# Kernel optimization log

Hardware: AMD Instinct MI355X
Metric: run time of the kernel (lower is better)

The kernel has to match this reference:

```python
"""One inference step of a hybrid decoder trunk (parallel head groups: S5 diagonal SSM + HGRN2 gated linear recurrence, dense SwiGLU FFN).

Inputs:
  x_prompt      (BATCH, SEQ, D_MODEL)       new sequences, positions 0..SEQ-1
  x_sample      (DEC_BATCH, DEC_SEQ, D_MODEL) new tokens of running sequences at positions PAST_LEN..PAST_LEN+DEC_SEQ-1
  state_s5_re   (DEPTH, DEC_BATCH, S5_GROUPS, S5_STATE)  real part of S5 complex state
  state_s5_im   (DEPTH, DEC_BATCH, S5_GROUPS, S5_STATE)  imaginary part of S5 complex state
  state_hgrn    (DEPTH, DEC_BATCH, HG_HEADS, HG_HEAD_DIM, HG_HEAD_DIM)  HGRN2 matrix state
  + weights (leading DEPTH axis where per-layer; lb_param shared across layers)
Output tuple:
  (y_prompt (BATCH, SEQ, D_MODEL), y_sample (DEC_BATCH, DEC_SEQ, D_MODEL),
   s5_re_prompt (DEPTH, BATCH, S5_GROUPS, S5_STATE), s5_im_prompt (same), hgrn_prompt (DEPTH, BATCH, HG_HEADS, HG_HEAD_DIM, HG_HEAD_DIM),
   s5_re_sample (DEPTH, DEC_BATCH, S5_GROUPS, S5_STATE), s5_im_sample (same), hgrn_sample (DEPTH, DEC_BATCH, HG_HEADS, HG_HEAD_DIM, HG_HEAD_DIM))
"""
import math
import jax, jax.numpy as jnp
from jax import lax

D_MODEL = 1024
BATCH = 8
SEQ = 2048
DEPTH = 1
DEC_BATCH = 128
DEC_SEQ = 8

MIX_WIDTH = D_MODEL
S5_WIDTH = MIX_WIDTH // 2
S5_GROUP = 16
S5_GROUPS = S5_WIDTH // S5_GROUP
S5_STATE = 64
HG_WIDTH = MIX_WIDTH - S5_WIDTH
HG_HEAD_DIM = 128
HG_HEADS = HG_WIDTH // HG_HEAD_DIM
HG_CHUNK = 64
IN_COLS = S5_WIDTH + 4 * HG_WIDTH
D_FF = ((-(-8 * D_MODEL // 3) + 255) // 256) * 256
EPS = 1e-6
DT_MIN = 1e-3
DT_MAX = 1e-1


def rmsnorm(x, g):
    xf = x.astype(jnp.float32)
    r = xf * lax.rsqrt(jnp.mean(xf * xf, axis=-1, keepdims=True) + EPS)
    return (r * g.astype(jnp.float32)).astype(x.dtype)


def s5_discretize(a_re, a_im, log_dt, b_re, b_im):
    """Zero-order hold: Abar = exp(A dt), Bbar = (Abar - 1)/A * B (complex, as re/im pairs)."""
    f32 = jnp.float32
    a_re = a_re.astype(f32); a_im = a_im.astype(f32)
    dt = jnp.exp(log_dt.astype(f32))[:, None]
    mag = jnp.exp(a_re * dt)
    ab_re = mag * jnp.cos(a_im * dt)
    ab_im = mag * jnp.sin(a_im * dt)
    den = a_re * a_re + a_im * a_im
    nr = ab_re - 1.0
    ni = ab_im
    f_re = (nr * a_re + ni * a_im) / den
    f_im = (ni * a_re - nr * a_im) / den
    b_re = b_re.astype(f32); b_im = b_im.astype(f32)
    bb_re = f_re[..., None] * b_re - f_im[..., None] * b_im
    bb_im = f_re[..., None] * b_im + f_im[..., None] * b_re
    return ab_re, ab_im, bb_re, bb_im


def s5_combine(e1, e2):
    a1r, a1i, b1r, b1i = e1
    a2r, a2i, b2r, b2i = e2
    return (a2r * a1r - a2i * a1i,
            a2r * a1i + a2i * a1r,
            a2r * b1r - a2i * b1i + b2r,
            a2r * b1i + a2i * b1r + b2i)


def s5_mixer(u, h0_re, h0_im, a_re, a_im, log_dt, b_re, b_im, c_re, c_im, d_skip, w_glu):
    """u: (B, T, S5_WIDTH); h0: (B, G, N). Returns GLU output and final complex state."""
    f32 = jnp.float32
    B_, T, _ = u.shape
    ab_re, ab_im, bb_re, bb_im = s5_discretize(a_re, a_im, log_dt, b_re, b_im)
    uf = u.astype(f32)
    ug = uf.reshape(B_, T, S5_GROUPS, S5_GROUP)
    bu_re = jnp.einsum('btgc,gnc->btgn', ug, bb_re)
    bu_im = jnp.einsum('btgc,gnc->btgn', ug, bb_im)
    h0_re = h0_re.astype(f32); h0_im = h0_im.astype(f32)
    bu_re = bu_re.at[:, 0].add(ab_re * h0_re - ab_im * h0_im)
    bu_im = bu_im.at[:, 0].add(ab_re * h0_im + ab_im * h0_re)
    a_r = jnp.broadcast_to(ab_re, bu_re.shape)
    a_i = jnp.broadcast_to(ab_im, bu_im.shape)
    _, _, h_re, h_im = lax.associative_scan(s5_combine, (a_r, a_i, bu_re, bu_im), axis=1)
    y = (jnp.einsum('btgn,gcn->btgc', h_re, c_re.astype(f32))
         - jnp.einsum('btgn,gcn->btgc', h_im, c_im.astype(f32)))
    y = y.reshape(B_, T, S5_WIDTH) + d_skip.astype(f32) * uf
    g = jax.nn.gelu(y)
    out = g * jax.nn.sigmoid(g @ w_glu.astype(f32))
    return out.astype(u.dtype), h_re[:, -1], h_im[:, -1]


def hgrn2_mixer(q, fz, iv, og, lb, s0, g_norm):
    """q, fz, iv, og: (B, T, HG_WIDTH); lb: (HG_WIDTH,); s0: (B, H, dk, dv).
    f = lb + (1-lb) sigmoid(fz); S_t = diag(f_t) S_{t-1} + (1-f_t) outer i_t; o_t = S_t^T q_t."""
    f32 = jnp.float32
    B_, T, _ = q.shape
    f = lb + (1.0 - lb) * jax.nn.sigmoid(fz.astype(f32))
    log_f = jnp.log(f)
    k = 1.0 - f
    chunk = math.gcd(HG_CHUNK, T)
    n_chunks = T // chunk

    def to_chunks(t):
        t = t.astype(f32).reshape(B_, n_chunks, chunk, HG_HEADS, HG_HEAD_DIM)
        return t.transpose(1, 0, 3, 2, 4)

    qc, kc, vc, lc = (to_chunks(t) for t in (q, k, iv, log_f))
    causal = jnp.tril(jnp.ones((chunk, chunk), dtype=bool))[:, :, None]

    def step(S, xs):
        qb, kb, vb, lfb = xs
        G = jnp.cumsum(lfb, axis=-2)
        diff = G[..., :, None, :] - G[..., None, :, :]
        decay = jnp.where(causal, jnp.exp(jnp.where(causal, diff, 0.0)), 0.0)
        att = jnp.einsum('bhtk,bhsk,bhtsk->bhts', qb, kb, decay)
        o = (jnp.einsum('bhts,bhsv->bhtv', att, vb)
             + jnp.einsum('bhtk,bhkv->bhtv', qb * jnp.exp(G), S))
        g_last = G[..., -1:, :]
        S_new = (jnp.exp(g_last[..., 0, :])[..., None] * S
                 + jnp.einsum('bhsk,bhsv->bhkv', kb * jnp.exp(g_last - G), vb))
        return S_new, o

    S_last, o = lax.scan(step, s0.astype(f32), (qc, kc, vc, lc))
    o = o.transpose(1, 0, 3, 2, 4).reshape(B_, T, HG_HEADS, HG_HEAD_DIM)
    o = o * lax.rsqrt(jnp.mean(o * o, axis=-1, keepdims=True) + EPS) * g_norm.astype(f32)
    gate = jax.nn.silu(og.astype(f32)).reshape(B_, T, HG_HEADS, HG_HEAD_DIM)
    o = (o * gate).reshape(B_, T, HG_WIDTH)
    return o.astype(q.dtype), S_last


def trunk(x, st_re, st_im, st_hg, lb_param, norm_mix, w_in, s5_a_re, s5_a_im, s5_log_dt,
          s5_b_re, s5_b_im, s5_c_re, s5_c_im, s5_d, s5_w_glu, hg_norm, w_out,
          norm_ffn, w_gate, w_up, w_down, norm_final):
    lb_all = jnp.cumsum(jax.nn.softmax(lb_param.astype(jnp.float32), axis=0), axis=0)
    new_re, new_im, new_hg = [], [], []
    for l in range(DEPTH):
        h = rmsnorm(x, norm_mix[l])
        proj = h @ w_in[l]
        u = proj[..., :S5_WIDTH]
        q = proj[..., S5_WIDTH:S5_WIDTH + HG_WIDTH]
        fz = proj[..., S5_WIDTH + HG_WIDTH:S5_WIDTH + 2 * HG_WIDTH]
        iv = proj[..., S5_WIDTH + 2 * HG_WIDTH:S5_WIDTH + 3 * HG_WIDTH]
        og = proj[..., S5_WIDTH + 3 * HG_WIDTH:]
        y5, h_re, h_im = s5_mixer(u, st_re[l], st_im[l], s5_a_re[l], s5_a_im[l], s5_log_dt[l],
                                  s5_b_re[l], s5_b_im[l], s5_c_re[l], s5_c_im[l], s5_d[l], s5_w_glu[l])
        yh, S_hg = hgrn2_mixer(q, fz, iv, og, lb_all[l], st_hg[l], hg_norm[l])
        x = x + jnp.concatenate([y5, yh], axis=-1) @ w_out[l]
        h2 = rmsnorm(x, norm_ffn[l])
        x = x + (jax.nn.silu(h2 @ w_gate[l]) * (h2 @ w_up[l])) @ w_down[l]
        new_re.append(h_re); new_im.append(h_im); new_hg.append(S_hg)
    y = rmsnorm(x, norm_final)
    return y, jnp.stack(new_re), jnp.stack(new_im), jnp.stack(new_hg)


def setup_inputs(seed: int = 0) -> dict:
    key = jax.random.key(seed)
    ks = jax.random.split(key, 32)
    f32 = jnp.float32
    nrm = lambda k, s, sc: jax.random.normal(k, s, f32) * sc
    n_idx = jnp.arange(S5_STATE, dtype=f32)
    a_re = -0.5 * jnp.exp(nrm(ks[5], (DEPTH, S5_GROUPS, S5_STATE), 0.02))
    a_im = jnp.pi * n_idx + nrm(ks[6], (DEPTH, S5_GROUPS, S5_STATE), 0.01)
    log_dt = jax.random.uniform(ks[7], (DEPTH, S5_GROUPS), f32, math.log(DT_MIN), math.log(DT_MAX))
    return {
        "x_prompt": nrm(ks[0], (BATCH, SEQ, D_MODEL), 1.0),
        "x_sample": nrm(ks[1], (DEC_BATCH, DEC_SEQ, D_MODEL), 1.0),
        "state_s5_re": nrm(ks[2], (DEPTH, DEC_BATCH, S5_GROUPS, S5_STATE), 0.5),
        "state_s5_im": nrm(ks[3], (DEPTH, DEC_BATCH, S5_GROUPS, S5_STATE), 0.5),
        "state_hgrn": nrm(ks[4], (DEPTH, DEC_BATCH, HG_HEADS, HG_HEAD_DIM, HG_HEAD_DIM), 0.5),
        "lb_param": nrm(ks[8], (DEPTH + 1, HG_WIDTH), 0.5),
        "norm_mix": 1.0 + nrm(ks[9], (DEPTH, D_MODEL), 0.02),
        "w_in": nrm(ks[10], (DEPTH, D_MODEL, IN_COLS), D_MODEL ** -0.5),
        "s5_a_re": a_re,
        "s5_a_im": a_im,
        "s5_log_dt": log_dt,
        "s5_b_re": nrm(ks[11], (DEPTH, S5_GROUPS, S5_STATE, S5_GROUP), (2 * S5_GROUP) ** -0.5),
        "s5_b_im": nrm(ks[12], (DEPTH, S5_GROUPS, S5_STATE, S5_GROUP), (2 * S5_GROUP) ** -0.5),
        "s5_c_re": nrm(ks[13], (DEPTH, S5_GROUPS, S5_GROUP, S5_STATE), (2 * S5_STATE) ** -0.5),
        "s5_c_im": nrm(ks[14], (DEPTH, S5_GROUPS, S5_GROUP, S5_STATE), (2 * S5_STATE) ** -0.5),
        "s5_d": nrm(ks[15], (DEPTH, S5_WIDTH), 1.0),
        "s5_w_glu": nrm(ks[16], (DEPTH, S5_WIDTH, S5_WIDTH), S5_WIDTH ** -0.5),
        "hg_norm": 1.0 + nrm(ks[17], (DEPTH, HG_HEAD_DIM), 0.02),
        "w_out": nrm(ks[18], (DEPTH, MIX_WIDTH, D_MODEL), MIX_WIDTH ** -0.5),
        "norm_ffn": 1.0 + nrm(ks[19], (DEPTH, D_MODEL), 0.02),
        "w_gate": nrm(ks[20], (DEPTH, D_MODEL, D_FF), D_MODEL ** -0.5),
        "w_up": nrm(ks[21], (DEPTH, D_MODEL, D_FF), D_MODEL ** -0.5),
        "w_down": nrm(ks[22], (DEPTH, D_FF, D_MODEL), D_FF ** -0.5),
        "norm_final": 1.0 + nrm(ks[23], (D_MODEL,), 0.02),
    }


def reference(x_prompt, x_sample, state_s5_re, state_s5_im, state_hgrn, lb_param, norm_mix, w_in,
              s5_a_re, s5_a_im, s5_log_dt, s5_b_re, s5_b_im, s5_c_re, s5_c_im, s5_d, s5_w_glu,
              hg_norm, w_out, norm_ffn, w_gate, w_up, w_down, norm_final):
    f32 = jnp.float32
    bp = x_prompt.shape[0]
    zero_re = jnp.zeros((DEPTH, bp, S5_GROUPS, S5_STATE), f32)
    zero_hg = jnp.zeros((DEPTH, bp, HG_HEADS, HG_HEAD_DIM, HG_HEAD_DIM), f32)
    y_prompt, p_re, p_im, p_hg = trunk(
        x_prompt, zero_re, zero_re, zero_hg, lb_param, norm_mix, w_in, s5_a_re, s5_a_im, s5_log_dt,
        s5_b_re, s5_b_im, s5_c_re, s5_c_im, s5_d, s5_w_glu, hg_norm, w_out,
        norm_ffn, w_gate, w_up, w_down, norm_final)
    y_sample, s_re, s_im, s_hg = trunk(
        x_sample, state_s5_re, state_s5_im, state_hgrn, lb_param, norm_mix, w_in, s5_a_re, s5_a_im,
        s5_log_dt, s5_b_re, s5_b_im, s5_c_re, s5_c_im, s5_d, s5_w_glu, hg_norm, w_out,
        norm_ffn, w_gate, w_up, w_down, norm_final)
    return (y_prompt, y_sample, p_re, p_im, p_hg, s_re, s_im, s_hg)
```

## Files before the change

kernel.hip:

```cpp
#include <hip/hip_runtime.h>
#include <hip/hip_cooperative_groups.h>
#include <cstdio>
#include <cstdint>
namespace cg = cooperative_groups;
#define MK_N_LAUNCHES 1
namespace pg8 {
#define PG8_LAS __attribute__((address_space(3)))
typedef unsigned short bf16_t;
typedef short bf16x8 __attribute__((ext_vector_type(8)));
typedef float f32x4 __attribute__((ext_vector_type(4)));
typedef unsigned u32x4 __attribute__((ext_vector_type(4)));
constexpr int BM = 256, BK = 64, HALF = 128, HTB = HALF * BK * 2  , STAGE_BYTES = 8 * HTB, NXCD = 8, WGM = 8;

__host__ __device__ __forceinline__ int lds_byte(int r, int c) { const int st = (r >> 4) * 2 + (c >> 5), rr = r & 15, cc = c & 31, ob = rr * 64 + cc * 2; return st * 1024 + (ob ^ (((ob >> 9) & 1) << 5)); }
__host__ __device__ __forceinline__ void stage_rc(int b, int& R, int& C) { const int st = b / 1024, sb = b % 1024, swz = sb ^ (((sb >> 9) & 1) << 5); R = (st >> 1) * 16 + swz / 64; C = (st & 1) * 32 + (swz % 64) / 2; }
__host__ __device__ __forceinline__ int perm32(int rho) { const int n = rho >> 4, i = rho & 15; return 8 * (i >> 2) + 4 * n + (i & 3); }

struct Unit { int pm, pn; };
struct Gemm { const bf16_t* A; const bf16_t* Bt; int M, N, K; };

struct StaticOrder {
    int nM, nN, nwg, G, c;
    __host__ __device__ void init(int M, int N, int G_, int c_) { nM = M / BM; nN = N / BM; nwg = nM * nN; G = G_; c = c_; }
    __host__ __device__ bool next(int i, Unit& u) const {
        const long L = (long)i * G + c; if (L >= nwg) return false;
        int wgid = (int)L; { const int q = nwg / NXCD, r = nwg % NXCD, xcd = wgid % NXCD, off = wgid / NXCD; wgid = (xcd < r ? xcd * (q + 1) : r * (q + 1) + (xcd - r) * q) + off; }
        const int nig = WGM * nN, gid = wgid / nig, fm = gid * WGM, gsz = (nM - fm) < WGM ? (nM - fm) : WGM;
        u.pm = fm + ((wgid % nig) % gsz); u.pn = (wgid % nig) / gsz; return true;
    }
    __device__ __forceinline__ void a_ready(const Unit&) const {}
    __device__ __forceinline__ void done(const Unit&) const {}
};

__device__ __forceinline__ unsigned cvt_pk_bf16(float lo, float hi) { unsigned r; asm volatile("v_cvt_pk_bf16_f32 %0, %1, %2" : "=v"(r) : "v"(lo), "v"(hi)); return r; }
template <class Epi, class Sched, bool ALIGN_EPI = false, bool SP2 = false, bool AGM = false  >
__device__ __forceinline__ void gemm_phase(PG8_LAS unsigned char* lds, const Gemm g, const Sched& S, const Epi& E) {
    const int tid = threadIdx.x, wid = __builtin_amdgcn_readfirstlane(tid >> 6), lane = tid & 63, wr = wid >> 2, wc = wid & 3, fr = lane & 15, fq = lane >> 4;
    const int K = g.K, nt = K / BK;
    unsigned voffA[2], voffB[2];
#pragma unroll
    for (int i = 0; i < 2; ++i) { int R, C; stage_rc(tid * 16 + i * 8192, R, C); const int Rb = Epi::PERM ? ((R & ~31) + perm32(R & 31)) : R;
        voffA[i] = AGM ? (unsigned)((((C >> 4) * g.M + R) * 16 + (C & 15)) * 2) : (unsigned)(R * K + C) * 2u; voffB[i] = (unsigned)(Rb * K + C) * 2u; }
    const size_t kstep = (size_t)(BK * 2);
    const size_t hstep = (size_t)HALF * K * 2;
    const size_t tstep = 2 * hstep;
    const size_t kstepA = AGM ? (size_t)4 * g.M * 32 : kstep, hstepA = AGM ? (size_t)HALF * 32 : hstep, tstepA = 2 * hstepA;
    const unsigned ldsw = (unsigned)wid * 1024u;
    const int aoff = lds_byte(wr * 64 + fr, fq * 8), boff = lds_byte(wc * 32 + fr, fq * 8);
#define PG8_SA(b, h) (((b) * 2 + (h)) * HTB)
#define PG8_SB(b, h) ((4 + (b) * 2 + (h)) * HTB)
#define PG8_STAGE(bufoff, gbase, voff) do { _Pragma("unroll") for (int _i = 0; _i < 2; ++_i) \
        __builtin_amdgcn_global_load_lds((const unsigned*)((const char*)(gbase) + (voff)[_i]), (PG8_LAS unsigned*)(lds + (bufoff) + ldsw + _i * 8192), 16, 0, 0); } while (0)
#define PG8_LDA(dst, b, h) do { _Pragma("unroll") for (int m = 0; m < 4; ++m) _Pragma("unroll") for (int k = 0; k < 2; ++k) dst[m][k] = *(const PG8_LAS bf16x8*)(lds + PG8_SA(b, h) + aoff + m * 2048 + k * 1024); } while (0)
#define PG8_LDB(dst, b, h) do { _Pragma("unroll") for (int n = 0; n < 2; ++n) _Pragma("unroll") for (int k = 0; k < 2; ++k) dst[n][k] = *(const PG8_LAS bf16x8*)(lds + PG8_SB(b, h) + boff + n * 2048 + k * 1024); } while (0)
#define PG8_MMA(ai, bj, At, Bt) do { __builtin_amdgcn_s_setprio(1); _Pragma("unroll") for (int m = 0; m < 4; ++m) _Pragma("unroll") for (int n = 0; n < 2; ++n) _Pragma("unroll") for (int k = 0; k < 2; ++k) \
        acc[ai][bj][m][n] = __builtin_amdgcn_mfma_f32_16x16x32_bf16(Bt[n][k], At[m][k], acc[ai][bj][m][n], 0, 0, 0); __builtin_amdgcn_s_setprio(0); } while (0)
#define PG8_WAIT_V(n) asm volatile("s_waitcnt vmcnt(" #n ")" ::: "memory")
#define PG8_WAIT_L(n) asm volatile("s_waitcnt lgkmcnt(" #n ")" ::: "memory")
#define PG8_BAR __builtin_amdgcn_s_barrier()
#define PG8_SCHED __builtin_amdgcn_sched_barrier(0)
    Unit cur, nxt; int ui = 0;
    if (!S.next(0, cur)) return;
    f32x4 acc[2][2][4][2];
#pragma unroll
    for (int a = 0; a < 2; ++a)
#pragma unroll
        for (int b = 0; b < 2; ++b)
#pragma unroll
            for (int m = 0; m < 4; ++m)
#pragma unroll
                for (int n = 0; n < 2; ++n) acc[a][b][m][n] = (f32x4){0.f, 0.f, 0.f, 0.f};
    bf16x8 At[4][2], B0[2][2], B1[2][2];
    const char* cA = (const char*)g.A + (size_t)cur.pm * tstepA; const char* cB = (const char*)g.Bt + (size_t)cur.pn * tstep;
    S.a_ready(cur);
    if constexpr (SP2) {
        PG8_STAGE(PG8_SB(0, 0), cB, voffB); PG8_STAGE(PG8_SB(0, 1), cB + hstep, voffB); PG8_STAGE(PG8_SA(0, 0), cA, voffA); PG8_STAGE(PG8_SA(0, 1), cA + hstepA, voffA);
        if (wr == 1) PG8_BAR;
        PG8_WAIT_V(2); PG8_BAR;
        PG8_STAGE(PG8_SB(1, 0), cB + kstep, voffB); PG8_STAGE(PG8_SA(1, 0), cA + kstepA, voffA); PG8_STAGE(PG8_SB(1, 1), cB + hstep + kstep, voffB);
        PG8_WAIT_V(6); PG8_BAR;
    } else {
        PG8_STAGE(PG8_SB(0, 0), cB, voffB); PG8_STAGE(PG8_SA(0, 0), cA, voffA); PG8_STAGE(PG8_SB(0, 1), cB + hstep, voffB); PG8_STAGE(PG8_SA(0, 1), cA + hstepA, voffA);
        if (wr == 1) PG8_BAR;
        PG8_WAIT_V(4); PG8_BAR;
        PG8_STAGE(PG8_SB(1, 0), cB + kstep, voffB); PG8_STAGE(PG8_SA(1, 0), cA + kstepA, voffA); PG8_STAGE(PG8_SB(1, 1), cB + hstep + kstep, voffB);
        PG8_WAIT_V(6); PG8_BAR;
    }
    for (;;) {
        const bool has_next = S.next(ui + 1, nxt);
        const char* nA = has_next ? (const char*)g.A + (size_t)nxt.pm * tstepA : cA; const char* nB = has_next ? (const char*)g.Bt + (size_t)nxt.pn * tstep : cB;
        for (int t = 0; t < nt; t += 2) {
            const bool last = (t == nt - 2);
            const char* a1 = cA + (size_t)(t + 1) * kstepA;
            const char* a2 = last ? nA : cA + (size_t)(t + 2) * kstepA; const char* b2 = last ? nB : cB + (size_t)(t + 2) * kstep;
            const char* a3 = a2 + kstepA; const char* b3 = b2 + kstep;
            if (last && has_next) S.a_ready(nxt);
            if constexpr (SP2) {
            PG8_LDB(B0, 0, 0); PG8_LDB(B1, 0, 1); PG8_SCHED; PG8_LDA(At, 0, 0); PG8_STAGE(PG8_SA(1, 1), a1 + hstepA, voffA);
            PG8_WAIT_V(8); PG8_WAIT_L(0); PG8_BAR; PG8_MMA(0, 0, At, B0); PG8_MMA(0, 1, At, B1); PG8_BAR; PG8_SCHED;
            PG8_LDA(At, 0, 1); PG8_STAGE(PG8_SB(0, 0), b2, voffB); PG8_STAGE(PG8_SB(0, 1), b2 + hstep, voffB); PG8_STAGE(PG8_SA(0, 0), a2, voffA);
            PG8_WAIT_V(8); PG8_WAIT_L(0); PG8_BAR; PG8_MMA(1, 0, At, B0); PG8_MMA(1, 1, At, B1); PG8_BAR; PG8_SCHED;
            PG8_LDB(B0, 1, 0); PG8_LDB(B1, 1, 1); PG8_SCHED; PG8_LDA(At, 1, 0); PG8_STAGE(PG8_SA(0, 1), a2 + hstepA, voffA);
            PG8_WAIT_V(8); PG8_WAIT_L(0); PG8_BAR; PG8_MMA(0, 0, At, B0); PG8_MMA(0, 1, At, B1); PG8_BAR; PG8_SCHED;
            PG8_LDA(At, 1, 1); PG8_STAGE(PG8_SB(1, 0), b3, voffB); PG8_STAGE(PG8_SB(1, 1), b3 + hstep, voffB); PG8_STAGE(PG8_SA(1, 0), a3, voffA);
            PG8_WAIT_V(8); PG8_WAIT_L(0); PG8_BAR; PG8_MMA(1, 0, At, B0); PG8_MMA(1, 1, At, B1); PG8_BAR; PG8_SCHED;
            } else {
            PG8_LDB(B0, 0, 0); PG8_SCHED; PG8_LDA(At, 0, 0); PG8_STAGE(PG8_SA(1, 1), a1 + hstepA, voffA);
            PG8_WAIT_L(8); PG8_BAR; PG8_WAIT_L(0); PG8_MMA(0, 0, At, B0); PG8_BAR; PG8_SCHED;
            PG8_LDB(B1, 0, 1); PG8_STAGE(PG8_SB(0, 0), b2, voffB);
            PG8_BAR; PG8_WAIT_L(0); PG8_MMA(0, 1, At, B1); PG8_BAR;
            PG8_LDA(At, 0, 1); PG8_STAGE(PG8_SA(0, 0), a2, voffA);
            PG8_BAR; PG8_WAIT_L(0); PG8_MMA(1, 0, At, B0); PG8_BAR; PG8_SCHED;
            PG8_STAGE(PG8_SB(0, 1), b2 + hstep, voffB);
            PG8_WAIT_V(6); PG8_BAR; PG8_MMA(1, 1, At, B1); PG8_BAR;
            PG8_LDB(B0, 1, 0); PG8_SCHED; PG8_LDA(At, 1, 0); PG8_STAGE(PG8_SA(0, 1), a2 + hstepA, voffA);
            PG8_WAIT_L(8); PG8_BAR; PG8_WAIT_L(0); PG8_MMA(0, 0, At, B0); PG8_BAR; PG8_SCHED;
            PG8_LDB(B1, 1, 1); PG8_STAGE(PG8_SB(1, 0), b3, voffB);
            PG8_BAR; PG8_WAIT_L(0); PG8_MMA(0, 1, At, B1); PG8_BAR;
            PG8_LDA(At, 1, 1); PG8_STAGE(PG8_SA(1, 0), a3, voffA);
            PG8_BAR; PG8_WAIT_L(0); PG8_MMA(1, 0, At, B0); PG8_BAR; PG8_SCHED;
            PG8_STAGE(PG8_SB(1, 1), b3 + hstep, voffB);
            PG8_WAIT_V(6); PG8_BAR; PG8_MMA(1, 1, At, B1); PG8_BAR;
            }
        }
        if constexpr (ALIGN_EPI) { if (wr == 0) PG8_BAR; }
        if constexpr (!Epi::AFTER_DRAIN) { E(acc, cur, wr, wc, fr, fq); S.done(cur); }
        if (!has_next) break;
#pragma unroll
        for (int a = 0; a < 2; ++a)
#pragma unroll
            for (int b = 0; b < 2; ++b)
#pragma unroll
                for (int m = 0; m < 4; ++m)
#pragma unroll
                    for (int n = 0; n < 2; ++n) acc[a][b][m][n] = (f32x4){0.f, 0.f, 0.f, 0.f};
        cur = nxt; cA = nA; cB = nB; ++ui;
        if constexpr (ALIGN_EPI) { if (wr == 1) PG8_BAR; }
    }
    PG8_WAIT_V(0);
    if constexpr (!ALIGN_EPI) { if (wr == 0) PG8_BAR; }
    PG8_BAR;
    if constexpr (Epi::AFTER_DRAIN) { E.fused(acc, cur, wr, wc, fr, fq, lds, wid, lane); S.done(cur); }
#undef PG8_SA
#undef PG8_SB
#undef PG8_STAGE
#undef PG8_LDA
#undef PG8_LDB
#undef PG8_MMA
#undef PG8_WAIT_V
#undef PG8_WAIT_L
#undef PG8_BAR
#undef PG8_SCHED
}
}

#ifndef S5_SIMPLE
#define S5_SIMPLE 0
#endif
#ifndef HG_SIMPLE
#define HG_SIMPLE 0
#endif
#ifndef REP0
#define REP0 1
#define REP1 1
#define REP2 1
#define REP3 1
#define REP4 1
#define REP6 1
#endif
#ifndef REP_S5
#define REP_S5 1
#endif
#ifndef REP_HGA
#define REP_HGA 1
#endif
#ifndef REP_HGC
#define REP_HGC 1
#endif
#ifndef MK_N_LAUNCHES
#define MK_N_LAUNCHES 1
#endif
constexpr int DM = 1024, PB_B = 8, PB_T = 2048, SB_B = 128, SB_T = 8;
constexpr int MP = PB_B * PB_T, MS = SB_B * SB_T, MTOK = MP + MS;
constexpr int S5W = 512, S5G = 32, S5C = 16, S5N = 64;
constexpr int HGW = 512, HD = 128, HH = 4;
constexpr int INC = 2560, DFF = 2816;
constexpr float EPS = 1e-6f;
constexpr int NPH = 8;
constexpr size_t O_Y = 0, O_PRE = (size_t)MTOK * DM, O_PIM = O_PRE + 16384, O_PHG = O_PIM + 16384, O_SRE = O_PHG + 524288, O_SIM = O_SRE + 262144, O_SHG = O_SIM + 262144;
constexpr size_t MiB = 1u << 20;
constexpr size_t WS_CTL = 0, WS_WIN = 2 * MiB, WS_WGLU = 7 * MiB, WS_WOUT = 8 * MiB, WS_WGU = 10 * MiB, WS_WD = 21 * MiB;
constexpr size_t WS_XN = 27 * MiB, WS_PB = 61 * MiB, WS_FZ = 129 * MiB, WS_ACT = 61 * MiB, WS_GY = 163 * MiB, WS_OH = 180 * MiB, WS_MIX = 197 * MiB, WS_END = 234 * MiB;
constexpr int PBW = 2048;
constexpr int LDS_BYTES = 147456;
constexpr int NWAVES = 8;
constexpr int CW_SS1 = 16384, CW_SS2 = 36864, CW_CNT = 57344, CW_CNTS = 61440;

#define GAS __attribute__((address_space(1)))
#define LAS __attribute__((address_space(3)))
typedef unsigned short bf16;
typedef unsigned v4u __attribute__((ext_vector_type(4)));
typedef unsigned v2u __attribute__((ext_vector_type(2)));
typedef float f32x4 __attribute__((ext_vector_type(4)));
#define LDS_WAIT() asm volatile("s_waitcnt lgkmcnt(0)" ::: "memory")
__device__ __forceinline__ unsigned f2bf(float f) { unsigned u = __builtin_bit_cast(unsigned, f); return (u + 0x7fffu + ((u >> 16) & 1u)) >> 16; }
__device__ __forceinline__ unsigned pk2(float lo, float hi) { return f2bf(lo) | (f2bf(hi) << 16); }
__device__ __forceinline__ float bf2f(unsigned short h) { return __builtin_bit_cast(float, (unsigned)h << 16); }
__device__ __forceinline__ float bflo(unsigned w) { return __builtin_bit_cast(float, w << 16); }
__device__ __forceinline__ float bfhi(unsigned w) { return __builtin_bit_cast(float, w & 0xffff0000u); }
__device__ __forceinline__ float sigmoidf_(float x) { return 1.0f / (1.0f + __expf(-x)); }
__device__ __forceinline__ float siluf_(float x) { return x / (1.0f + __expf(-x)); }
__device__ __forceinline__ float gelu_tanh(float x) { const float z = 1.5957691216057308f * (x + 0.044715f * x * x * x); return x / (1.0f + __expf(-z)); }
__device__ __forceinline__ float wave_sum(float v) {
#pragma unroll
    for (int o = 1; o < 64; o <<= 1) v += __shfl_xor(v, o);
    return v;
}

struct Args { const float* in[24]; float* out; unsigned char* ws; int ph_lo, ph_hi; };

struct Frame {
    LAS unsigned char* lds;
    int tid, lane, wave, G, bid;
    const float* in[24];
    float* out; unsigned char* ws;
};
__device__ __forceinline__ const float* xrow(const Frame& F, int m) { return m < MP ? F.in[0] + (size_t)m * DM : F.in[1] + (size_t)(m - MP) * DM; }

__device__ __forceinline__ void transpose_item(const float* W, int ldw, bf16* WT, int K, int k0, int sn0, int dn0, LAS float* scr, int lane) {
#pragma unroll 8
    for (int i = 0; i < 32; ++i) { const int kk = 2 * i + (lane >> 5); scr[kk * 33 + (lane & 31)] = W[(size_t)(k0 + kk) * ldw + sn0 + (lane & 31)]; }
    LDS_WAIT(); asm volatile("" ::: "memory");
    const int c = lane & 7;
#pragma unroll
    for (int j = 0; j < 4; ++j) { const int n = (lane >> 3) + 8 * j; const LAS float* s = scr + (8 * c) * 33 + n;
        v4u o; o.x = pk2(s[0 * 33], s[1 * 33]); o.y = pk2(s[2 * 33], s[3 * 33]); o.z = pk2(s[4 * 33], s[5 * 33]); o.w = pk2(s[6 * 33], s[7 * 33]);
        *(GAS v4u*)(WT + (size_t)(dn0 + n) * K + k0 + 8 * c) = o; }
    LDS_WAIT(); asm volatile("" ::: "memory");
}
__device__ __forceinline__ void rms_row_bf16(const float* xr_, const float* gain, bf16* orow, int lane) {
    const GAS f32x4* xr = (const GAS f32x4*)xr_ + lane;
    f32x4 v[4]; float s = 0.f;
#pragma unroll
    for (int j = 0; j < 4; ++j) { v[j] = xr[64 * j]; s += (v[j].x * v[j].x + v[j].y * v[j].y) + (v[j].z * v[j].z + v[j].w * v[j].w); }
    const float rstd = 1.0f / sqrtf(wave_sum(s) * (1.0f / DM) + EPS);
    GAS v2u* o8 = (GAS v2u*)orow + lane;
#pragma unroll
    for (int j = 0; j < 4; ++j) { const f32x4 g = ((const GAS f32x4*)gain)[lane + 64 * j]; v2u w; w.x = pk2(v[j].x * rstd * g.x, v[j].y * rstd * g.y); w.y = pk2(v[j].z * rstd * g.z, v[j].w * rstd * g.w); o8[64 * j] = w; }
}

__device__ __forceinline__ void s5_tables_item(Frame& F, int item);
__device__ __forceinline__ void p0_prologue(Frame& F) {
    for (int it = F.bid; it < 256; it += F.G) s5_tables_item(F, it);
    LAS float* scr = (LAS float*)(F.lds + F.wave * 16384);
    const int gw = F.bid * NWAVES + F.wave, NGW = F.G * NWAVES;
    bf16* WinT = (bf16*)(F.ws + WS_WIN); bf16* WgluT = (bf16*)(F.ws + WS_WGLU); bf16* WoutT = (bf16*)(F.ws + WS_WOUT); bf16* WguT = (bf16*)(F.ws + WS_WGU); bf16* WdT = (bf16*)(F.ws + WS_WD);
    constexpr int I_IN = (DM / 64) * (INC / 32), I_GLU = (S5W / 64) * (S5W / 32), I_OUT = (DM / 64) * (DM / 32), I_G = (DM / 64) * (DFF / 32), I_D = (DFF / 64) * (DM / 32);
    constexpr int NITEMS = I_IN + I_GLU + I_OUT + 2 * I_G + I_D;
    for (int it = gw; it < NITEMS; it += NGW) {
        int r = it;
        if (r < I_IN) { const int nblk = INC / 32, kb = r / nblk, nb = r % nblk, sn0 = nb * 32; const int seg = sn0 / 512, off = sn0 % 512;
            const int dseg = seg == 0 ? 0 : seg == 1 ? 1 : seg == 2 ? 4 : seg == 3 ? 2 : 3;
            transpose_item(F.in[7], INC, WinT, DM, kb * 64, sn0, dseg * 512 + off, scr, F.lane); continue; } r -= I_IN;
        if (r < I_GLU) { const int nblk = S5W / 32, kb = r / nblk, nb = r % nblk; transpose_item(F.in[16], S5W, WgluT, S5W, kb * 64, nb * 32, nb * 32, scr, F.lane); continue; } r -= I_GLU;
        if (r < I_OUT) { const int nblk = DM / 32, kb = r / nblk, nb = r % nblk; transpose_item(F.in[18], DM, WoutT, DM, kb * 64, nb * 32, nb * 32, scr, F.lane); continue; } r -= I_OUT;
        if (r < I_G) { const int nblk = DFF / 32, kb = r / nblk, nb = r % nblk, sn0 = nb * 32; transpose_item(F.in[20], DFF, WguT, DM, kb * 64, sn0, 256 * (sn0 / 128) + (sn0 % 128), scr, F.lane); continue; } r -= I_G;
        if (r < I_G) { const int nblk = DFF / 32, kb = r / nblk, nb = r % nblk, sn0 = nb * 32; transpose_item(F.in[21], DFF, WguT, DM, kb * 64, sn0, 256 * (sn0 / 128) + 128 + (sn0 % 128), scr, F.lane); continue; } r -= I_G;
        { const int nblk = DM / 32, kb = r / nblk, nb = r % nblk; transpose_item(F.in[22], DM, WdT, DFF, kb * 64, nb * 32, nb * 32, scr, F.lane); }
    }
    bf16* XN = (bf16*)(F.ws + WS_XN);
    for (int m = gw; m < MTOK; m += NGW) rms_row_bf16(xrow(F, m), F.in[6], XN + (size_t)m * DM, F.lane);
}

using pg8::Unit; using pg8::u32x4; using pg8::cvt_pk_bf16; using pg8::BM; using pg8::HALF;
struct EpiIn {
    static constexpr bool PERM = true, AFTER_DRAIN = false;
    bf16* PB; float* FZ; bf16* U5;
    __device__ __forceinline__ void operator()(const pg8::f32x4 (&acc)[2][2][4][2], const Unit& u, int wr, int wc, int fr, int fq) const {
        const int row0 = u.pm * BM + wr * 64 + fr;
        if (u.pn < 2) { const int col0 = u.pn * BM + wc * 32 + 8 * fq;
#pragma unroll
            for (int ai = 0; ai < 2; ++ai)
#pragma unroll
                for (int m = 0; m < 4; ++m) { const size_t r = (size_t)(row0 + ai * HALF + m * 16);
#pragma unroll
                    for (int bj = 0; bj < 2; ++bj) { const int col = col0 + bj * HALF; const pg8::f32x4 v0 = acc[ai][bj][m][0], v1 = acc[ai][bj][m][1]; u32x4 w; w.x = cvt_pk_bf16(v0[0], v0[1]); w.y = cvt_pk_bf16(v0[2], v0[3]); w.z = cvt_pk_bf16(v1[0], v1[1]); w.w = cvt_pk_bf16(v1[2], v1[3]);
                        *(u32x4*)(U5 + ((size_t)(col >> 4) * MTOK + r) * 16 + (col & 15)) = w; } }
        } else if (u.pn < 8) { const int col0 = u.pn * BM + wc * 32 + 8 * fq;
#pragma unroll
            for (int ai = 0; ai < 2; ++ai)
#pragma unroll
                for (int m = 0; m < 4; ++m) { bf16* rowp = PB + (size_t)(row0 + ai * HALF + m * 16) * PBW + col0;
#pragma unroll
                    for (int bj = 0; bj < 2; ++bj) { const pg8::f32x4 v0 = acc[ai][bj][m][0], v1 = acc[ai][bj][m][1]; u32x4 w; w.x = cvt_pk_bf16(v0[0], v0[1]); w.y = cvt_pk_bf16(v0[2], v0[3]); w.z = cvt_pk_bf16(v1[0], v1[1]); w.w = cvt_pk_bf16(v1[2], v1[3]);
                        *(u32x4*)(rowp + bj * HALF) = w; } }
        } else { const int col0 = (u.pn - 8) * BM + wc * 32 + 8 * fq;
#pragma unroll
            for (int ai = 0; ai < 2; ++ai)
#pragma unroll
                for (int m = 0; m < 4; ++m) { float* rowp = FZ + (size_t)(row0 + ai * HALF + m * 16) * 512 + col0;
#pragma unroll
                    for (int bj = 0; bj < 2; ++bj)
#pragma unroll
                        for (int n = 0; n < 2; ++n) *(pg8::f32x4*)(rowp + bj * HALF + 4 * n) = acc[ai][bj][m][n]; }
        }
    }
};
struct EpiGlu {
    static constexpr bool PERM = true, AFTER_DRAIN = false;
    const bf16* GY; bf16* MIX;
    __device__ __forceinline__ void operator()(const pg8::f32x4 (&acc)[2][2][4][2], const Unit& u, int wr, int wc, int fr, int fq) const {
        const int row0 = u.pm * BM + wr * 64 + fr, col0 = u.pn * BM + wc * 32 + 8 * fq;
#pragma unroll
        for (int ai = 0; ai < 2; ++ai)
#pragma unroll
            for (int m = 0; m < 4; ++m) { const size_t r = (size_t)(row0 + ai * HALF + m * 16);
#pragma unroll
                for (int bj = 0; bj < 2; ++bj) { const int col = col0 + bj * HALF; const u32x4 g = *(const u32x4*)(GY + ((size_t)(col >> 4) * MTOK + r) * 16 + (col & 15)); const pg8::f32x4 v0 = acc[ai][bj][m][0], v1 = acc[ai][bj][m][1];
                    u32x4 w; w.x = cvt_pk_bf16(bflo(g.x) * sigmoidf_(v0[0]), bfhi(g.x) * sigmoidf_(v0[1])); w.y = cvt_pk_bf16(bflo(g.y) * sigmoidf_(v0[2]), bfhi(g.y) * sigmoidf_(v0[3]));
                    w.z = cvt_pk_bf16(bflo(g.z) * sigmoidf_(v1[0]), bfhi(g.z) * sigmoidf_(v1[1])); w.w = cvt_pk_bf16(bflo(g.w) * sigmoidf_(v1[2]), bfhi(g.w) * sigmoidf_(v1[3]));
                    *(u32x4*)(MIX + r * DM + col0 + bj * HALF) = w; } }
    }
};
__device__ __forceinline__ float rstd_of(float ss) { return 1.0f / sqrtf(ss * (1.0f / DM) + EPS); }
__device__ __forceinline__ float atomic_read_f32(float* p) { return __hip_atomic_fetch_add(p, 0.0f, __ATOMIC_RELAXED, __HIP_MEMORY_SCOPE_AGENT); }
__device__ __forceinline__ void wait_count(unsigned* cnt, unsigned want) {
    for (unsigned sp = 0; sp < (1u << 22); ++sp) { if (__hip_atomic_load(cnt, __ATOMIC_RELAXED, __HIP_MEMORY_SCOPE_AGENT) >= want) break; __builtin_amdgcn_s_sleep(2); }
}
struct EpiOut {
    static constexpr bool PERM = true, AFTER_DRAIN = false;
    const float* xp; float* Y; bf16* XN; const float* gain; float* SS1;
    __device__ __forceinline__ void operator()(const pg8::f32x4 (&acc)[2][2][4][2], const Unit& u, int wr, int wc, int fr, int fq) const {
        const int row0 = u.pm * BM + wr * 64 + fr, col0 = u.pn * BM + wc * 32 + 8 * fq;
        pg8::f32x4 gn[2][2];
#pragma unroll
        for (int bj = 0; bj < 2; ++bj)
#pragma unroll
            for (int n = 0; n < 2; ++n) gn[bj][n] = *(const pg8::f32x4*)(gain + col0 + bj * HALF + 4 * n);
#pragma unroll
        for (int ai = 0; ai < 2; ++ai)
#pragma unroll
            for (int m = 0; m < 4; ++m) { const int row = row0 + ai * HALF + m * 16; const size_t off = (size_t)row * DM + col0; float ss = 0.f;
#pragma unroll
                for (int bj = 0; bj < 2; ++bj) { const pg8::f32x4 x0 = *(const pg8::f32x4*)(xp + off + bj * HALF) + acc[ai][bj][m][0], x1 = *(const pg8::f32x4*)(xp + off + bj * HALF + 4) + acc[ai][bj][m][1];
                    *(pg8::f32x4*)(Y + off + bj * HALF) = x0; *(pg8::f32x4*)(Y + off + bj * HALF + 4) = x1;
                    ss += (x0[0] * x0[0] + x0[1] * x0[1]) + (x0[2] * x0[2] + x0[3] * x0[3]) + (x1[0] * x1[0] + x1[1] * x1[1]) + (x1[2] * x1[2] + x1[3] * x1[3]);
                    const pg8::f32x4 h0 = x0 * gn[bj][0], h1 = x1 * gn[bj][1]; u32x4 w; w.x = cvt_pk_bf16(h0[0], h0[1]); w.y = cvt_pk_bf16(h0[2], h0[3]); w.z = cvt_pk_bf16(h1[0], h1[1]); w.w = cvt_pk_bf16(h1[2], h1[3]);
                    *(u32x4*)(XN + off + bj * HALF) = w; }
                ss += __shfl_xor(ss, 16); ss += __shfl_xor(ss, 32);
                if (fq == 0) __hip_atomic_fetch_add(SS1 + row, ss, __ATOMIC_RELAXED, __HIP_MEMORY_SCOPE_AGENT); }
    }
};
struct EpiAct {
    static constexpr bool PERM = true, AFTER_DRAIN = false;
    bf16* ACT; const float* SS1;
    __device__ __forceinline__ void operator()(const pg8::f32x4 (&acc)[2][2][4][2], const Unit& u, int wr, int wc, int fr, int fq) const {
        const int row0 = u.pm * BM + wr * 64 + fr, col0 = u.pn * HALF + wc * 32 + 8 * fq;
#pragma unroll
        for (int ai = 0; ai < 2; ++ai)
#pragma unroll
            for (int m = 0; m < 4; ++m) { const int row = row0 + ai * HALF + m * 16; const float rs = rstd_of(SS1[row]);
                const pg8::f32x4 g0 = acc[ai][0][m][0] * rs, g1 = acc[ai][0][m][1] * rs, u0 = acc[ai][1][m][0] * rs, u1 = acc[ai][1][m][1] * rs;
                u32x4 w; w.x = cvt_pk_bf16(siluf_(g0[0]) * u0[0], siluf_(g0[1]) * u0[1]); w.y = cvt_pk_bf16(siluf_(g0[2]) * u0[2], siluf_(g0[3]) * u0[3]);
                w.z = cvt_pk_bf16(siluf_(g1[0]) * u1[0], siluf_(g1[1]) * u1[1]); w.w = cvt_pk_bf16(siluf_(g1[2]) * u1[2], siluf_(g1[3]) * u1[3]);
                *(u32x4*)(ACT + (size_t)row * DFF + col0) = w; }
    }
};
struct EpiDown {
    static constexpr bool PERM = true, AFTER_DRAIN = false;
    float* Y; const float* gain; float* SS2; unsigned* cnt;
    __device__ __forceinline__ void operator()(pg8::f32x4 (&acc)[2][2][4][2], const Unit& u, int wr, int wc, int fr, int fq) const {
        const int row0 = u.pm * BM + wr * 64 + fr, col0 = u.pn * BM + wc * 32 + 8 * fq;
#pragma unroll
        for (int ai = 0; ai < 2; ++ai)
#pragma unroll
            for (int m = 0; m < 4; ++m) { const int row = row0 + ai * HALF + m * 16; const size_t off = (size_t)row * DM + col0; float ss = 0.f;
#pragma unroll
                for (int bj = 0; bj < 2; ++bj) { const pg8::f32x4 x0 = *(const pg8::f32x4*)(Y + off + bj * HALF) + acc[ai][bj][m][0], x1 = *(const pg8::f32x4*)(Y + off + bj * HALF + 4) + acc[ai][bj][m][1];
                    acc[ai][bj][m][0] = x0; acc[ai][bj][m][1] = x1;
                    ss += (x0[0] * x0[0] + x0[1] * x0[1]) + (x0[2] * x0[2] + x0[3] * x0[3]) + (x1[0] * x1[0] + x1[1] * x1[1]) + (x1[2] * x1[2] + x1[3] * x1[3]); }
                ss += __shfl_xor(ss, 16); ss += __shfl_xor(ss, 32);
                if (fq == 0) __hip_atomic_fetch_add(SS2 + row, ss, __ATOMIC_RELAXED, __HIP_MEMORY_SCOPE_AGENT); }
        asm volatile("s_waitcnt vmcnt(0)" ::: "memory");
        unsigned* c = cnt + 64 * u.pm;
        if (threadIdx.x % 64 == 0) __hip_atomic_fetch_add(c, 1u, __ATOMIC_RELAXED, __HIP_MEMORY_SCOPE_AGENT);
        wait_count(c, 32u);
        pg8::f32x4 gn[2][2];
#pragma unroll
        for (int bj = 0; bj < 2; ++bj)
#pragma unroll
            for (int n = 0; n < 2; ++n) gn[bj][n] = *(const pg8::f32x4*)(gain + col0 + bj * HALF + 4 * n);
        float rs[2][4];
#pragma unroll
        for (int ai = 0; ai < 2; ++ai)
#pragma unroll
            for (int m = 0; m < 4; ++m) { float s = 0.f; if (fq == 0) s = atomic_read_f32(SS2 + row0 + ai * HALF + m * 16); rs[ai][m] = rstd_of(__shfl(s, fr)); }
#pragma unroll
        for (int ai = 0; ai < 2; ++ai)
#pragma unroll
            for (int m = 0; m < 4; ++m) { const size_t off = (size_t)(row0 + ai * HALF + m * 16) * DM + col0;
#pragma unroll
                for (int bj = 0; bj < 2; ++bj) { *(pg8::f32x4*)(Y + off + bj * HALF) = acc[ai][bj][m][0] * rs[ai][m] * gn[bj][0]; *(pg8::f32x4*)(Y + off + bj * HALF + 4) = acc[ai][bj][m][1] * rs[ai][m] * gn[bj][1]; } }
    }
};

typedef float f32x16 __attribute__((ext_vector_type(16)));
typedef short s16x8 __attribute__((ext_vector_type(8)));
constexpr size_t WS_U5 = WS_OH, WS_T5 = 231 * MiB;
constexpr size_t T5_STRIDE = 73728, T5_VG = 32768, T5_KC = 65536;
constexpr int S5_LD = 136;
__device__ __forceinline__ void s5_tables_item(Frame& F, int item) {
    const int tid = F.tid, g = item >> 3, part = item & 7;
    LAS float* Pre = (LAS float*)F.lds; LAS float* Pim = Pre + 9 * 64; LAS float* Ff = Pim + 9 * 64;
    LAS float* Cre = Ff + 128, * Cim = Cre + 1024, * Bre = Cim + 1024, * Bim = Bre + 1024;
    if (tid < 64) { const int n = tid;
        const float a_re = F.in[8][g * S5N + n], a_im = F.in[9][g * S5N + n], dt = expf(F.in[10][g]);
        const float mag = expf(a_re * dt), ab_re = mag * cosf(a_im * dt), ab_im = mag * sinf(a_im * dt);
        const float den = a_re * a_re + a_im * a_im, nr = ab_re - 1.0f, ni = ab_im;
        Ff[n] = (nr * a_re + ni * a_im) / den; Ff[64 + n] = (ni * a_re - nr * a_im) / den;
        float pr = 1.f, pi = 0.f;
#pragma unroll
        for (int j = 0; j < 9; ++j) { Pre[j * 64 + n] = pr; Pim[j * 64 + n] = pi; const float t = pr * ab_re - pi * ab_im; pi = pr * ab_im + pi * ab_re; pr = t; }
    }
    __syncthreads();
#pragma unroll
    for (int i = 0; i < 2; ++i) { const int idx = tid + 512 * i;
        { const int c = idx >> 6, n = idx & 63; Cre[c * 64 + n] = F.in[13][(size_t)(g * 16 + c) * S5N + n]; Cim[c * 64 + n] = F.in[14][(size_t)(g * 16 + c) * S5N + n]; }
        { const int n = idx >> 4, c = idx & 15; const float br = F.in[11][(size_t)(g * S5N + n) * 16 + c], bi = F.in[12][(size_t)(g * S5N + n) * 16 + c], fr = Ff[n], fi = Ff[64 + n];
          Bre[n * 16 + c] = fr * br - fi * bi; Bim[n * 16 + c] = fr * bi + fi * br; } }
    __syncthreads();
    bf16* WG = (bf16*)(F.ws + WS_T5 + (size_t)g * T5_STRIDE); bf16* VG = (bf16*)(F.ws + WS_T5 + (size_t)g * T5_STRIDE + T5_VG); bf16* KC = (bf16*)(F.ws + WS_T5 + (size_t)g * T5_STRIDE + T5_KC);
    if (tid < 256) { const int j = part, c = tid >> 4, cp = tid & 15; float acc = 0.f;
#pragma unroll 4
        for (int n = 0; n < 64; ++n) { const float cr = Cre[c * 64 + n], ci = Cim[c * 64 + n], pr = Pre[j * 64 + n], pi = Pim[j * 64 + n];
            const float xr = cr * pr - ci * pi, xi = cr * pi + ci * pr; acc += xr * Bre[n * 16 + cp] - xi * Bim[n * 16 + cp]; }
        KC[j * 256 + tid] = (bf16)f2bf(acc);
    } else if (part == 0) KC[2048 + tid - 256] = 0;
#pragma unroll
    for (int i = 0; i < 4; ++i) { const int idx = tid + 512 * i, np = 16 * part + (idx >> 7), k = idx & 127, s = k >> 4, cp = k & 15, n = np & 63;
        const float pr = Pre[(7 - s) * 64 + n], pi = Pim[(7 - s) * 64 + n], br = Bre[n * 16 + cp], bi = Bim[n * 16 + cp];
        WG[np * 128 + k] = (bf16)f2bf(np < 64 ? pr * br - pi * bi : pr * bi + pi * br); }
#pragma unroll
    for (int i = 0; i < 4; ++i) { const int idx = tid + 512 * i, col = 16 * part + (idx >> 7), np = idx & 127, t = col >> 4, c = col & 15, n = np & 63;
        const float pr = Pre[(t + 1) * 64 + n], pi = Pim[(t + 1) * 64 + n], cr = Cre[c * 64 + n], ci = Cim[c * 64 + n];
        VG[col * 128 + np] = (bf16)f2bf(np < 64 ? cr * pr - ci * pi : -(cr * pi + ci * pr)); }
    __syncthreads();
}
constexpr int L5_WG = 0, L5_VG = 34816, L5_KC = 69632, L5_U = 74240, L5_HS = 91648, L5_HL = 109056, L5_L8 = 141824;
__device__ __forceinline__ void s5_item(Frame& F, int item) {
    const int tid = F.tid, lane = F.lane, wave = F.wave;
    const int g = item & 31, b8 = item >> 5;
    LAS bf16* WgT = (LAS bf16*)(F.lds + L5_WG); LAS bf16* VgT = (LAS bf16*)(F.lds + L5_VG); LAS bf16* Kc = (LAS bf16*)(F.lds + L5_KC);
    LAS bf16* Us = (LAS bf16*)(F.lds + L5_U); LAS bf16* HS = (LAS bf16*)(F.lds + L5_HS); LAS float* HL = (LAS float*)(F.lds + L5_HL); LAS float* L8 = (LAS float*)(F.lds + L5_L8);
    LAS bf16* YS = (LAS bf16*)(F.lds + L5_HL);
    const bf16* U5 = (const bf16*)(F.ws + WS_U5) + (size_t)g * MTOK * 16; bf16* GY = (bf16*)(F.ws + WS_GY) + (size_t)g * MTOK * 16;
    { const bf16* WG = (const bf16*)(F.ws + WS_T5 + (size_t)g * T5_STRIDE); const bf16* VG = WG + T5_VG / 2; const bf16* KC = WG + T5_KC / 2;
#pragma unroll
      for (int i = 0; i < 4; ++i) { const int p = tid + 512 * i, r = p >> 4, kg = (p & 15) * 8; *(LAS v4u*)(WgT + r * S5_LD + kg) = *(const v4u*)(WG + r * 128 + kg); *(LAS v4u*)(VgT + r * S5_LD + kg) = *(const v4u*)(VG + r * 128 + kg); }
      if (tid < 288) *(LAS v4u*)(Kc + tid * 8) = *(const v4u*)(KC + tid * 8); }
    float qr[9], qi[9];
    { const float a_re = F.in[8][g * S5N + lane], a_im = F.in[9][g * S5N + lane], dt = expf(F.in[10][g]);
      const float mag = expf(a_re * dt); float p8r = mag * cosf(a_im * dt), p8i = mag * sinf(a_im * dt);
#pragma unroll
      for (int i = 0; i < 3; ++i) { const float t = p8r * p8r - p8i * p8i; p8i = 2.0f * p8r * p8i; p8r = t; }
      qr[0] = 1.f; qi[0] = 0.f;
#pragma unroll
      for (int i = 1; i < 9; ++i) { qr[i] = qr[i - 1] * p8r - qi[i - 1] * p8i; qi[i] = qr[i - 1] * p8i + qi[i - 1] * p8r; } }
    const float dl = F.in[15][g * 16 + (lane & 15)];
    const int rb = wave >> 2, cb = wave & 3, r32 = lane & 31, hh = lane >> 5;
    float h_re = 0.f, h_im = 0.f;
    float sre[2], sim[2];
#pragma unroll
    for (int i = 0; i < 2; ++i) { const size_t idx = (size_t)((16 * b8 + 2 * wave + i) * S5G + g) * S5N + lane; sre[i] = F.in[2][idx]; sim[i] = F.in[3][idx]; }
    v4u un0, un1;
    { const v4u* src = (const v4u*)(U5 + (size_t)(b8 * PB_T) * 16); un0 = src[tid]; un1 = src[tid + 512]; }
    for (int seg = 0; seg < 5; ++seg) {
        const bool samp = (seg == 4);
        const int tok0 = samp ? MP + 128 * b8 : b8 * PB_T + seg * 512;
        { const int p0 = tid, p1 = tid + 512;
          *(LAS v4u*)(Us + (p0 >> 4) * S5_LD + ((p0 >> 1) & 7) * 16 + (p0 & 1) * 8) = un0; *(LAS v4u*)(Us + (p1 >> 4) * S5_LD + ((p1 >> 1) & 7) * 16 + (p1 & 1) * 8) = un1;
          if (seg < 3) { const v4u* src = (const v4u*)(U5 + (size_t)(b8 * PB_T + (seg + 1) * 512) * 16); un0 = src[tid]; un1 = src[tid + 512]; }
          else if (seg == 3) { const v4u* src = (const v4u*)(U5 + (size_t)(MP + 128 * b8) * 16); if (tid < 256) un0 = src[tid]; } }
        __syncthreads();
        { f32x16 acc = {};
#pragma unroll
          for (int s = 0; s < 8; ++s) { const s16x8 a = *(const LAS s16x8*)(Us + (32 * rb + r32) * S5_LD + s * 16 + 8 * hh); const s16x8 b = *(const LAS s16x8*)(WgT + (32 * cb + r32) * S5_LD + s * 16 + 8 * hh);
              acc = __builtin_amdgcn_mfma_f32_32x32x16_bf16(a, b, acc, 0, 0, 0); }
#pragma unroll
          for (int r = 0; r < 16; ++r) HL[(32 * rb + (r & 3) + 8 * (r >> 2) + 4 * hh) * 128 + 32 * cb + r32] = acc[r]; }
        __syncthreads();
        if (!samp) {
            float xr[8], xi[8], lr[9], li[9];
#pragma unroll
            for (int i = 0; i < 8; ++i) { xr[i] = HL[(8 * wave + i) * 128 + lane]; xi[i] = HL[(8 * wave + i) * 128 + 64 + lane]; }
            lr[0] = 0.f; li[0] = 0.f;
#pragma unroll
            for (int i = 0; i < 8; ++i) { lr[i + 1] = qr[1] * lr[i] - qi[1] * li[i] + xr[i]; li[i + 1] = qr[1] * li[i] + qi[1] * lr[i] + xi[i]; }
            L8[wave * 128 + lane] = lr[8]; L8[wave * 128 + 64 + lane] = li[8];
            __syncthreads();
            float cr = h_re, ci = h_im, mr = h_re, mi = h_im;
#pragma unroll
            for (int w = 0; w < 8; ++w) { const float tr = L8[w * 128 + lane], ti = L8[w * 128 + 64 + lane];
                const float nr = qr[8] * cr - qi[8] * ci + tr, ni = qr[8] * ci + qi[8] * cr + ti; cr = nr; ci = ni; if (w + 1 == wave) { mr = cr; mi = ci; } }
            h_re = cr; h_im = ci;
#pragma unroll
            for (int i = 0; i < 8; ++i) { const float sr = lr[i] + qr[i] * mr - qi[i] * mi, si = li[i] + qr[i] * mi + qi[i] * mr;
                HS[(8 * wave + i) * S5_LD + lane] = (bf16)f2bf(sr); HS[(8 * wave + i) * S5_LD + 64 + lane] = (bf16)f2bf(si); }
            if (seg == 3 && wave == 0) { F.out[O_PRE + (size_t)(b8 * S5G + g) * S5N + lane] = h_re; F.out[O_PIM + (size_t)(b8 * S5G + g) * S5N + lane] = h_im; }
        } else {
#pragma unroll
            for (int i = 0; i < 2; ++i) { const int r = 2 * wave + i; const size_t idx = (size_t)((16 * b8 + r) * S5G + g) * S5N + lane;
                HS[r * S5_LD + lane] = (bf16)f2bf(sre[i]); HS[r * S5_LD + 64 + lane] = (bf16)f2bf(sim[i]);
                F.out[O_SRE + idx] = qr[1] * sre[i] - qi[1] * sim[i] + HL[r * 128 + lane]; F.out[O_SIM + idx] = qr[1] * sim[i] + qi[1] * sre[i] + HL[r * 128 + 64 + lane]; }
        }
        __syncthreads();
        if (!(samp && rb == 1)) { f32x16 acc = {};
            const int tl = 2 * cb + ((lane >> 4) & 1), c = lane & 15;
#pragma unroll
            for (int s = 0; s < 8; ++s) if (s <= 2 * cb + 1) { const int j = tl - s, jj = j < 0 ? 8 : j;
                const s16x8 a = *(const LAS s16x8*)(Us + (32 * rb + r32) * S5_LD + s * 16 + 8 * hh); const s16x8 b = *(const LAS s16x8*)(Kc + (jj * 16 + c) * 16 + 8 * hh);
                acc = __builtin_amdgcn_mfma_f32_32x32x16_bf16(a, b, acc, 0, 0, 0); }
#pragma unroll
            for (int kb = 0; kb < 8; ++kb) { const s16x8 a = *(const LAS s16x8*)(HS + (32 * rb + r32) * S5_LD + kb * 16 + 8 * hh); const s16x8 b = *(const LAS s16x8*)(VgT + (32 * cb + r32) * S5_LD + kb * 16 + 8 * hh);
                acc = __builtin_amdgcn_mfma_f32_32x32x16_bf16(a, b, acc, 0, 0, 0); }
#pragma unroll
            for (int r = 0; r < 16; ++r) { const int row = 32 * rb + (r & 3) + 8 * (r >> 2) + 4 * hh;
                const float u = bf2f(Us[row * S5_LD + tl * 16 + c]); YS[row * 128 + 32 * cb + r32] = (bf16)f2bf(gelu_tanh(acc[r] + dl * u)); }
        }
        __syncthreads();
        { v4u* dst = (v4u*)(GY + (size_t)tok0 * 16);
          if (!samp) { dst[tid] = *(const LAS v4u*)(YS + tid * 8); dst[tid + 512] = *(const LAS v4u*)(YS + (tid + 512) * 8); }
          else if (tid < 256) dst[tid] = *(const LAS v4u*)(YS + tid * 8); }
        __syncthreads();
    }
}
typedef float f32x4v __attribute__((ext_vector_type(4)));
constexpr int HG_LDQ = 136, HG_LDT = 72;
constexpr size_t WS_DSC = WS_XN;
constexpr size_t WS_DEC = WS_CTL + 1 * MiB;
#define HG_GATES(NEEDQ) \
    float gl[16], kk[16], qq[16]; float run = 0.f; \
    _Pragma("unroll") for (int i = 0; i < 16; ++i) { const size_t tok = (size_t)(tok0 + 16 * tq + i); const float fz = FZ[tok * 512 + col]; if (NEEDQ) qq[i] = bf2f(PB[tok * PBW + 512 + col]); \
        const float sg = 1.0f / (1.0f + __expf(-fz)), f = lb + (1.0f - lb) * sg; kk[i] = 1.0f - f; run += __log2f(f); gl[i] = run; } \
    TOT[tq * 128 + ch] = run;
#define HG_VT_LOAD() \
    _Pragma("unroll") for (int i = 0; i < 2; ++i) { const int p = tid + 512 * i, vg = p >> 6, tk = p & 63; const v4u w = *(const v4u*)(PB + (size_t)(tok0 + tk) * PBW + 1024 + h * HD + vg * 8); \
        LAS bf16* d = Vt + (vg * 8) * HG_LDT + tk; d[0] = (bf16)(w.x & 0xffffu); d[HG_LDT] = (bf16)(w.x >> 16); d[2 * HG_LDT] = (bf16)(w.y & 0xffffu); d[3 * HG_LDT] = (bf16)(w.y >> 16); \
        d[4 * HG_LDT] = (bf16)(w.z & 0xffffu); d[5 * HG_LDT] = (bf16)(w.z >> 16); d[6 * HG_LDT] = (bf16)(w.w & 0xffffu); d[7 * HG_LDT] = (bf16)(w.w >> 16); }

constexpr int LA_KT = 0, LA_VT = 18432, LA_TOT = 36864;
__device__ __forceinline__ void hgA_item(Frame& F, int item) {
    const int tid = F.tid, lane = F.lane, wave = F.wave;
    const int bh = item >> 5, chunk = item & 31, b = bh >> 2, h = bh & 3, tok0 = b * PB_T + chunk * 64;
    LAS bf16* Kt = (LAS bf16*)(F.lds + LA_KT); LAS bf16* Vt = (LAS bf16*)(F.lds + LA_VT); LAS float* TOT = (LAS float*)(F.lds + LA_TOT);
    const bf16* PB = (const bf16*)(F.ws + WS_PB); const float* FZ = (const float*)(F.ws + WS_FZ);
    bf16* DSC = (bf16*)(F.ws + WS_DSC) + (size_t)item * HD * HD; float* DEC = (float*)(F.ws + WS_DEC) + (size_t)item * HD;
    const int ch = tid & 127, tq = tid >> 7, col = h * HD + ch;
    const float lb = 1.0f / (1.0f + expf(F.in[5][512 + col] - F.in[5][col]));
    HG_GATES(false)
    HG_VT_LOAD()
    __syncthreads();
    { const float t0 = TOT[ch], t1 = TOT[128 + ch], t2 = TOT[256 + ch], t3 = TOT[384 + ch];
      const float glast = (t0 + t1) + (t2 + t3), off = (tq == 0 ? 0.f : tq == 1 ? t0 : tq == 2 ? t0 + t1 : t0 + t1 + t2);
      unsigned kp[8];
#pragma unroll
      for (int i = 0; i < 16; ++i) { const unsigned kb = f2bf(kk[i] * __builtin_amdgcn_exp2f(glast - (off + gl[i]))); if (i & 1) kp[i >> 1] |= kb << 16; else kp[i >> 1] = kb; }
      LAS v4u* kd = (LAS v4u*)(Kt + ch * HG_LDT + 16 * tq); v4u a, c2; a.x = kp[0]; a.y = kp[1]; a.z = kp[2]; a.w = kp[3]; c2.x = kp[4]; c2.y = kp[5]; c2.z = kp[6]; c2.w = kp[7]; kd[0] = a; kd[1] = c2;
      if (tq == 0) DEC[ch] = __builtin_amdgcn_exp2f(glast); }
    __syncthreads();
    { const int r32 = lane & 31, hh = lane >> 5, kb = wave >> 1;
#pragma unroll
      for (int vbi = 0; vbi < 2; ++vbi) { const int vb = 2 * (wave & 1) + vbi; f32x16 acc = {};
#pragma unroll
          for (int ks = 0; ks < 4; ++ks) { const s16x8 a = *(const LAS s16x8*)(Kt + (32 * kb + r32) * HG_LDT + 16 * ks + 8 * hh); const s16x8 bb = *(const LAS s16x8*)(Vt + (32 * vb + r32) * HG_LDT + 16 * ks + 8 * hh);
              acc = __builtin_amdgcn_mfma_f32_32x32x16_bf16(a, bb, acc, 0, 0, 0); }
          bf16* dst = DSC + (size_t)(32 * vb + r32) * HD + 32 * kb + 4 * hh;
#pragma unroll
          for (int q = 0; q < 4; ++q) { v2u w; w.x = pk2(acc[4 * q], acc[4 * q + 1]); w.y = pk2(acc[4 * q + 2], acc[4 * q + 3]); *(v2u*)(dst + 8 * q) = w; } } }
    __syncthreads();
}
__device__ __forceinline__ void hg_scan(Frame& F) {
    bf16* DSC = (bf16*)(F.ws + WS_DSC); const float* DEC = (const float*)(F.ws + WS_DEC);
    for (int T = F.bid * 512 + F.tid; T < 32 * 4096; T += F.G * 512) {
        const int bh = T >> 12, e = T & 4095, v = e >> 5, k4 = (e & 31) * 4;
        f32x4 S = {0.f, 0.f, 0.f, 0.f};
#pragma unroll 1
        for (int c0 = 0; c0 < 32; c0 += 8) {
            v2u x[8]; f32x4 d[8];
#pragma unroll
            for (int c = 0; c < 8; ++c) { const size_t it = (size_t)(bh * 32 + c0 + c); x[c] = *(const v2u*)(DSC + (it * HD + v) * HD + k4); d[c] = *(const f32x4*)(DEC + it * HD + k4); }
#pragma unroll
            for (int c = 0; c < 8; ++c) { const size_t it = (size_t)(bh * 32 + c0 + c); v2u o; o.x = pk2(S.x, S.y); o.y = pk2(S.z, S.w); *(v2u*)(DSC + (it * HD + v) * HD + k4) = o;
                S.x = d[c].x * S.x + bflo(x[c].x); S.y = d[c].y * S.y + bfhi(x[c].x); S.z = d[c].z * S.z + bflo(x[c].y); S.w = d[c].w * S.w + bfhi(x[c].y); }
        }
        float* o = F.out + O_PHG + (size_t)bh * HD * HD + (size_t)k4 * HD + v;
        o[0] = S.x; o[HD] = S.y; o[2 * HD] = S.z; o[3 * HD] = S.w;
    }
}
constexpr int LC_QS = 0, LC_QH = 17408, LC_KS = 34816, LC_VT = 52224, LC_AT = 70656, LC_SC = 79872, LC_TOT = 114688, LC_SS = 116736;
__device__ __forceinline__ void hgC_item(Frame& F, int item) {
    const int tid = F.tid, lane = F.lane, wave = F.wave;
    const int bh = item >> 5, chunk = item & 31, b = bh >> 2, h = bh & 3, tok0 = b * PB_T + chunk * 64;
    LAS bf16* Qs = (LAS bf16*)(F.lds + LC_QS); LAS bf16* Qh = (LAS bf16*)(F.lds + LC_QH); LAS bf16* Ks = (LAS bf16*)(F.lds + LC_KS); LAS bf16* Vt = (LAS bf16*)(F.lds + LC_VT);
    LAS bf16* At = (LAS bf16*)(F.lds + LC_AT); LAS bf16* SC = (LAS bf16*)(F.lds + LC_SC); LAS float* TOT = (LAS float*)(F.lds + LC_TOT); LAS float* SS = (LAS float*)(F.lds + LC_SS);
    const bf16* PB = (const bf16*)(F.ws + WS_PB); const float* FZ = (const float*)(F.ws + WS_FZ); bf16* MIX = (bf16*)(F.ws + WS_MIX);
    const bf16* DSC = (const bf16*)(F.ws + WS_DSC) + (size_t)item * HD * HD;
    const int ch = tid & 127, tq = tid >> 7, col = h * HD + ch;
    const float lb = 1.0f / (1.0f + expf(F.in[5][512 + col] - F.in[5][col]));
#pragma unroll
    for (int i = 0; i < 4; ++i) { const int p = tid + 512 * i, v = p >> 4, kg = (p & 15) * 8; *(LAS v4u*)(SC + v * HG_LDQ + kg) = *(const v4u*)(DSC + (size_t)v * HD + kg); }
    HG_GATES(true)
    HG_VT_LOAD()
    __syncthreads();
    { const float t0 = TOT[ch], t1 = TOT[128 + ch], t2 = TOT[256 + ch];
      const float gref = t0 + t1, off = (tq == 0 ? 0.f : tq == 1 ? t0 : tq == 2 ? gref : gref + t2);
#pragma unroll
      for (int i = 0; i < 16; ++i) { const float G = off + gl[i], e1 = __builtin_amdgcn_exp2f(G - gref), e2 = __builtin_amdgcn_rcpf(e1), e3 = __builtin_amdgcn_exp2f(G);
          Qs[(16 * tq + i) * HG_LDQ + ch] = (bf16)f2bf(qq[i] * e1); Ks[(16 * tq + i) * HG_LDQ + ch] = (bf16)f2bf(kk[i] * e2); Qh[(16 * tq + i) * HG_LDQ + ch] = (bf16)f2bf(qq[i] * e3); } }
    __syncthreads();
    const int r32 = lane & 31, hh = lane >> 5;
    if (wave < 4) { const int tb = wave >> 1, sb = wave & 1; f32x16 acc = {};
        if (sb <= tb) {
#pragma unroll
            for (int ks = 0; ks < 8; ++ks) { const s16x8 a = *(const LAS s16x8*)(Qs + (32 * tb + r32) * HG_LDQ + 16 * ks + 8 * hh); const s16x8 bb = *(const LAS s16x8*)(Ks + (32 * sb + r32) * HG_LDQ + 16 * ks + 8 * hh);
                acc = __builtin_amdgcn_mfma_f32_32x32x16_bf16(a, bb, acc, 0, 0, 0); } }
        const int s = 32 * sb + r32;
#pragma unroll
        for (int r = 0; r < 16; ++r) { const int t = 32 * tb + (r & 3) + 8 * (r >> 2) + 4 * hh; At[t * HG_LDT + s] = (s <= t) ? (bf16)f2bf(acc[r]) : (bf16)0; } }
    __syncthreads();
    const int tb = wave >> 2, vb = wave & 3, t = 32 * tb + r32;
    v2u og[4];
#pragma unroll
    for (int q = 0; q < 4; ++q) og[q] = *(const v2u*)(PB + (size_t)(tok0 + t) * PBW + 1536 + h * HD + 32 * vb + 8 * q + 4 * hh);
    f32x16 acc = {};
#pragma unroll
    for (int ks = 0; ks < 4; ++ks) if (ks < 2 * tb + 2) { const s16x8 a = *(const LAS s16x8*)(Vt + (32 * vb + r32) * HG_LDT + 16 * ks + 8 * hh); const s16x8 bb = *(const LAS s16x8*)(At + t * HG_LDT + 16 * ks + 8 * hh);
        acc = __builtin_amdgcn_mfma_f32_32x32x16_bf16(a, bb, acc, 0, 0, 0); }
#pragma unroll
    for (int ks = 0; ks < 8; ++ks) { const s16x8 a = *(const LAS s16x8*)(SC + (32 * vb + r32) * HG_LDQ + 16 * ks + 8 * hh); const s16x8 bb = *(const LAS s16x8*)(Qh + t * HG_LDQ + 16 * ks + 8 * hh);
        acc = __builtin_amdgcn_mfma_f32_32x32x16_bf16(a, bb, acc, 0, 0, 0); }
    { float ss = 0.f;
#pragma unroll
      for (int r = 0; r < 16; ++r) ss += acc[r] * acc[r];
      ss += __shfl_xor(ss, 32);
      if (hh == 0) SS[t * 4 + vb] = ss; }
    __syncthreads();
    { const f32x4 s4 = *(const LAS f32x4*)(SS + t * 4); const float rstd = 1.0f / sqrtf(((s4.x + s4.y) + (s4.z + s4.w)) * (1.0f / HD) + EPS);
#pragma unroll
      for (int q = 0; q < 4; ++q) { const int v0 = 32 * vb + 8 * q + 4 * hh; const f32x4 gn = *(const GAS f32x4*)(F.in[17] + v0);
          v2u w; w.x = pk2(acc[4 * q] * rstd * gn.x * siluf_(bflo(og[q].x)), acc[4 * q + 1] * rstd * gn.y * siluf_(bfhi(og[q].x)));
          w.y = pk2(acc[4 * q + 2] * rstd * gn.z * siluf_(bflo(og[q].y)), acc[4 * q + 3] * rstd * gn.w * siluf_(bfhi(og[q].y)));
          *(v2u*)(MIX + (size_t)(tok0 + t) * DM + 512 + h * HD + v0) = w; } }
    __syncthreads();
}
constexpr int LX_Q = 0, LX_K2 = 4096, LX_K3 = 8192, LX_V = 12288, LX_DEC = 16384, LX_ATT = 16896, LX_OP = 17152, LX_OT = 33536;
__device__ __forceinline__ void hgrn_sample_item(Frame& F, int idx) {
    const int tid = F.tid, b = idx >> 2, h = idx & 3;
    LAS float* Qs = (LAS float*)(F.lds + LX_Q); LAS float* K2 = (LAS float*)(F.lds + LX_K2); LAS float* K3 = (LAS float*)(F.lds + LX_K3); LAS float* Vs = (LAS float*)(F.lds + LX_V);
    LAS float* DEC = (LAS float*)(F.lds + LX_DEC); LAS float* ATT = (LAS float*)(F.lds + LX_ATT); LAS float* OP = (LAS float*)(F.lds + LX_OP); LAS float* OT = (LAS float*)(F.lds + LX_OT);
    const bf16* PB = (const bf16*)(F.ws + WS_PB); const float* FZ = (const float*)(F.ws + WS_FZ); bf16* MIX = (bf16*)(F.ws + WS_MIX);
    const float* S0 = F.in[4] + (size_t)idx * HD * HD; float* Sout = F.out + O_SHG + (size_t)idx * HD * HD;
    const int tok0 = MP + b * SB_T;
    const int v = tid & 127, kq = tid >> 7;
    float s0[32];
#pragma unroll
    for (int j = 0; j < 32; ++j) s0[j] = S0[(size_t)(32 * kq + j) * HD + v];
    if (tid < 128) { const int col = h * HD + tid; const float lb = 1.0f / (1.0f + expf(F.in[5][512 + col] - F.in[5][col]));
        float gl[8], kk[8], qq[8]; float run = 0.f;
#pragma unroll
        for (int t = 0; t < 8; ++t) { const size_t tok = (size_t)(tok0 + t); const float fz = FZ[tok * 512 + col]; qq[t] = bf2f(PB[tok * PBW + 512 + col]);
            const float sg = 1.0f / (1.0f + __expf(-fz)), f = lb + (1.0f - lb) * sg; kk[t] = 1.0f - f; run += __log2f(f); gl[t] = run; }
#pragma unroll
        for (int t = 0; t < 8; ++t) { Qs[t * 128 + tid] = qq[t] * __builtin_amdgcn_exp2f(gl[t]); K2[t * 128 + tid] = kk[t] * __builtin_amdgcn_exp2f(-gl[t]); K3[t * 128 + tid] = kk[t] * __builtin_amdgcn_exp2f(run - gl[t]); }
        DEC[tid] = __builtin_amdgcn_exp2f(run);
    } else if (tid < 256) { const int vv = tid - 128;
#pragma unroll
        for (int t = 0; t < 8; ++t) Vs[t * 128 + vv] = bf2f(PB[(size_t)(tok0 + t) * PBW + 1024 + h * HD + vv]);
    }
    __syncthreads();
    { const int p = tid >> 3, part = tid & 7, t = p >> 3, s = p & 7; float a = 0.f;
#pragma unroll
      for (int j = 0; j < 16; ++j) a += Qs[t * 128 + part + 8 * j] * K2[s * 128 + part + 8 * j];
      a += __shfl_xor(a, 1); a += __shfl_xor(a, 2); a += __shfl_xor(a, 4);
      if (part == 0) ATT[p] = (s <= t) ? a : 0.f; }
    float vr[8], o[8];
#pragma unroll
    for (int t = 0; t < 8; ++t) { vr[t] = Vs[t * 128 + v]; o[t] = 0.f; }
#pragma unroll
    for (int j = 0; j < 32; ++j) { const int k = 32 * kq + j; const float sv = s0[j]; float sn = DEC[k] * sv;
#pragma unroll
        for (int t = 0; t < 8; ++t) { o[t] += Qs[t * 128 + k] * sv; sn += K3[t * 128 + k] * vr[t]; }
        Sout[(size_t)k * HD + v] = sn; }
#pragma unroll
    for (int t = 0; t < 8; ++t) OP[(kq * 8 + t) * 128 + v] = o[t];
    __syncthreads();
#pragma unroll
    for (int r = 0; r < 2; ++r) { const int e = tid + 512 * r, t = e >> 7, vv = e & 127;
        float acc = (OP[(0 * 8 + t) * 128 + vv] + OP[(1 * 8 + t) * 128 + vv]) + (OP[(2 * 8 + t) * 128 + vv] + OP[(3 * 8 + t) * 128 + vv]);
#pragma unroll
        for (int s = 0; s < 8; ++s) acc += ATT[t * 8 + s] * Vs[s * 128 + vv];
        OT[t * 128 + vv] = acc; }
    __syncthreads();
    { const int t = F.wave, lane = F.lane; const float o0 = OT[t * 128 + 2 * lane], o1 = OT[t * 128 + 2 * lane + 1];
      const float rstd = 1.0f / sqrtf(wave_sum(o0 * o0 + o1 * o1) * (1.0f / HD) + EPS);
      const unsigned gw2 = *(const unsigned*)(PB + (size_t)(tok0 + t) * PBW + 1536 + h * HD + 2 * lane);
      const float g0 = F.in[17][2 * lane], g1 = F.in[17][2 * lane + 1];
      *(unsigned*)(MIX + (size_t)(tok0 + t) * DM + 512 + h * HD + 2 * lane) = pk2(o0 * rstd * g0 * siluf_(bflo(gw2)), o1 * rstd * g1 * siluf_(bfhi(gw2))); }
    __syncthreads();
}
constexpr int SG_LD = 68;
template <int KSTEPS  >
__device__ __forceinline__ void small_gemm_tile(Frame& F, const bf16* A, int lda, const bf16* Bt, int K, int r0, int c0, float (&v)[8]) {
    const int lane = F.lane, wave = F.wave, fr = lane & 15, fq = lane >> 4;
    f32x4v acc[4][4];
#pragma unroll
    for (int a = 0; a < 4; ++a)
#pragma unroll
        for (int b = 0; b < 4; ++b) acc[a][b] = (f32x4v){0.f, 0.f, 0.f, 0.f};
    const bf16* ap = A + (size_t)(r0 + fr) * lda + wave * (KSTEPS * 32) + 8 * fq;
    const bf16* bp = Bt + (size_t)(c0 + fr) * K + wave * (KSTEPS * 32) + 8 * fq;
#pragma unroll 2
    for (int ks = 0; ks < KSTEPS; ++ks) {
        s16x8 af[4], bf[4];
#pragma unroll
        for (int i = 0; i < 4; ++i) { af[i] = *(const s16x8*)(ap + (size_t)(16 * i) * lda + 32 * ks); bf[i] = *(const s16x8*)(bp + (size_t)(16 * i) * K + 32 * ks); }
#pragma unroll
        for (int a = 0; a < 4; ++a)
#pragma unroll
            for (int b = 0; b < 4; ++b) acc[a][b] = __builtin_amdgcn_mfma_f32_16x16x32_bf16(bf[b], af[a], acc[a][b], 0, 0, 0);
    }
    LAS float* part = (LAS float*)F.lds + wave * (64 * SG_LD);
#pragma unroll
    for (int a = 0; a < 4; ++a)
#pragma unroll
        for (int b = 0; b < 4; ++b) *(LAS f32x4v*)(part + (16 * a + fr) * SG_LD + 16 * b + 4 * fq) = acc[a][b];
    __syncthreads();
    { const int row = F.tid >> 3, cg8 = (F.tid & 7) * 8; const LAS float* p = (const LAS float*)F.lds + row * SG_LD + cg8;
      f32x4v s0 = {0.f, 0.f, 0.f, 0.f}, s1 = {0.f, 0.f, 0.f, 0.f};
#pragma unroll
      for (int w = 0; w < 8; ++w) { s0 += *(const LAS f32x4v*)(p + w * (64 * SG_LD)); s1 += *(const LAS f32x4v*)(p + w * (64 * SG_LD) + 4); }
      v[0] = s0[0]; v[1] = s0[1]; v[2] = s0[2]; v[3] = s0[3]; v[4] = s1[0]; v[5] = s1[1]; v[6] = s1[2]; v[7] = s1[3]; }
    __syncthreads();
}

__device__ __forceinline__ void outproj_sample_tile(Frame& F, int tile) {
    const int rm = tile >> 4, cn = tile & 15; float v[8];
    small_gemm_tile<4>(F, (const bf16*)(F.ws + WS_MIX), DM, (const bf16*)(F.ws + WS_WOUT), DM, MP + 64 * rm, 64 * cn, v);
    const int row = MP + 64 * rm + (F.tid >> 3), col = 64 * cn + 8 * (F.tid & 7); const size_t off = (size_t)row * DM + col;
    const float* xs = F.in[1] + (size_t)(row - MP) * DM + col; float* Y = F.out + O_Y; bf16* XN = (bf16*)(F.ws + WS_XN); float* SS1 = (float*)(F.ws + WS_CTL) + CW_SS1;
    const f32x4v xa = *(const f32x4v*)xs, xb = *(const f32x4v*)(xs + 4), ga = *(const f32x4v*)(F.in[19] + col), gb = *(const f32x4v*)(F.in[19] + col + 4);
    const f32x4v x0 = {xa[0] + v[0], xa[1] + v[1], xa[2] + v[2], xa[3] + v[3]}, x1 = {xb[0] + v[4], xb[1] + v[5], xb[2] + v[6], xb[3] + v[7]};
    *(f32x4v*)(Y + off) = x0; *(f32x4v*)(Y + off + 4) = x1;
    v4u w; w.x = pk2(x0[0] * ga[0], x0[1] * ga[1]); w.y = pk2(x0[2] * ga[2], x0[3] * ga[3]); w.z = pk2(x1[0] * gb[0], x1[1] * gb[1]); w.w = pk2(x1[2] * gb[2], x1[3] * gb[3]);
    *(v4u*)(XN + off) = w;
    float ss = (x0[0] * x0[0] + x0[1] * x0[1]) + (x0[2] * x0[2] + x0[3] * x0[3]) + (x1[0] * x1[0] + x1[1] * x1[1]) + (x1[2] * x1[2] + x1[3] * x1[3]);
    ss += __shfl_xor(ss, 1); ss += __shfl_xor(ss, 2); ss += __shfl_xor(ss, 4);
    if ((F.tid & 7) == 0) __hip_atomic_fetch_add(SS1 + row, ss, __ATOMIC_RELAXED, __HIP_MEMORY_SCOPE_AGENT);
}
__device__ __forceinline__ void down_sample_tile(Frame& F, int tile) {
    const int rm = tile >> 4, cn = tile & 15; float v[8];
    small_gemm_tile<11>(F, (const bf16*)(F.ws + WS_ACT), DFF, (const bf16*)(F.ws + WS_WD), DFF, MP + 64 * rm, 64 * cn, v);
    const int row = MP + 64 * rm + (F.tid >> 3), col = 64 * cn + 8 * (F.tid & 7); const size_t off = (size_t)row * DM + col;
    float* Y = F.out + O_Y; float* SS2 = (float*)(F.ws + WS_CTL) + CW_SS2; unsigned* cnt = (unsigned*)(F.ws + WS_CTL) + CW_CNTS + 64 * rm;
    const f32x4v xa = *(const f32x4v*)(Y + off), xb = *(const f32x4v*)(Y + off + 4), ga = *(const f32x4v*)(F.in[23] + col), gb = *(const f32x4v*)(F.in[23] + col + 4);
    const f32x4v x0 = {xa[0] + v[0], xa[1] + v[1], xa[2] + v[2], xa[3] + v[3]}, x1 = {xb[0] + v[4], xb[1] + v[5], xb[2] + v[6], xb[3] + v[7]};
    float ss = (x0[0] * x0[0] + x0[1] * x0[1]) + (x0[2] * x0[2] + x0[3] * x0[3]) + (x1[0] * x1[0] + x1[1] * x1[1]) + (x1[2] * x1[2] + x1[3] * x1[3]);
    ss += __shfl_xor(ss, 1); ss += __shfl_xor(ss, 2); ss += __shfl_xor(ss, 4);
    if ((F.tid & 7) == 0) __hip_atomic_fetch_add(SS2 + row, ss, __ATOMIC_RELAXED, __HIP_MEMORY_SCOPE_AGENT);
    asm volatile("s_waitcnt vmcnt(0)" ::: "memory");
    __syncthreads();
    if (F.tid == 0) { __hip_atomic_fetch_add(cnt, 1u, __ATOMIC_RELAXED, __HIP_MEMORY_SCOPE_AGENT); wait_count(cnt, 16u); }
    __syncthreads();
    float s = 0.f; if ((F.tid & 7) == 0) s = atomic_read_f32(SS2 + row);
    const float rs = rstd_of(__shfl(s, F.lane & ~7));
    *(f32x4v*)(Y + off) = (f32x4v){x0[0] * rs * ga[0], x0[1] * rs * ga[1], x0[2] * rs * ga[2], x0[3] * rs * ga[3]};
    *(f32x4v*)(Y + off + 4) = (f32x4v){x1[0] * rs * gb[0], x1[1] * rs * gb[1], x1[2] * rs * gb[2], x1[3] * rs * gb[3]};
}
typedef GAS unsigned gu32;
#define RLX_AGENT __ATOMIC_RELAXED, __HIP_MEMORY_SCOPE_AGENT
constexpr int MISC_OFF = LDS_BYTES - 512;
constexpr int CW_QUEUE = 8192;
constexpr int CW_BAR = 4096;
constexpr size_t CTL_ZERO_BYTES = 262144;
#define XB_TMO      128
#define XB_XCNT(j)  (256  + 64 * (j))
#define XB_XSUB(j)  (1280 + 64 * (j))
#define XB_XGEN(j)  (2304 + 64 * (j))
#define XB_TOP      3328
#define XB_TOPGEN   3392
#define XCD_BAR_WORDS 3456
#define XB_SPIN_CAP (1u << 18)

__device__ __forceinline__ unsigned xb_ld(unsigned* p)              { return __hip_atomic_load(p, __ATOMIC_RELAXED, __HIP_MEMORY_SCOPE_AGENT); }
__device__ __forceinline__ unsigned xb_add(unsigned* p, unsigned v) { return __hip_atomic_fetch_add(p, v, __ATOMIC_RELAXED, __HIP_MEMORY_SCOPE_AGENT); }
__device__ __forceinline__ unsigned xb_xcc_id() { return (unsigned)__builtin_amdgcn_s_getreg((3 << 11) | 20) & 0xFu; }
#define XB_SPIN(cond, bar) do { unsigned _sp = 0; while (cond) { __builtin_amdgcn_s_sleep(1); \
    if ((++_sp & 255u) == 0u) { if (xb_ld(&(bar)[XB_TMO])) break; if (_sp > XB_SPIN_CAP) { atomicAdd(&(bar)[XB_TMO], 1u); break; } } } } while (0)

struct XcdBarrier {
    unsigned* bar; unsigned x;
    volatile LAS unsigned* st;
};

__device__ __forceinline__ XcdBarrier xcd_barrier_post(unsigned* bar, volatile LAS unsigned* st) {
    XcdBarrier b; b.bar = bar; b.x = xb_xcc_id(); b.st = st;
    if (threadIdx.x == 0) (void)xb_add(&bar[XB_XCNT(b.x)], 1u);
    return b;
}
__device__ __forceinline__ void xcd_barrier_complete(unsigned* bar, unsigned x, unsigned& nloc, unsigned& nx) {
    const unsigned G = gridDim.x * gridDim.y * gridDim.z;
    unsigned sum, cnt, mine, sp = 0u;
    for (;;) {
        sum = 0u; cnt = 0u; mine = 0u;
#pragma unroll
        for (unsigned j = 0; j < 16; ++j) { const unsigned c = xb_ld(&bar[XB_XCNT(j)]); sum += c; cnt += (c > 0u) ? 1u : 0u; mine = (j == x) ? c : mine; }
        if (sum == G) break;
        __builtin_amdgcn_s_sleep(1);
        if ((++sp & 255u) == 0u) { if (xb_ld(&bar[XB_TMO])) break; if (sp > XB_SPIN_CAP) { atomicAdd(&bar[XB_TMO], 1u); break; } }
    }
    nloc = mine > 0u ? mine : 1u; nx = cnt > 0u ? cnt : 1u;
}

__device__ __forceinline__ void xcd_barrier(const XcdBarrier& b) {
    asm volatile("s_waitcnt vmcnt(0)" ::: "memory");
    __syncthreads();
    if (threadIdx.x == 0) {
        unsigned* bar = b.bar;
        __builtin_amdgcn_s_waitcnt(0);
        unsigned nloc = b.st[0], nx = b.st[1];
        if (nloc == 0u) { xcd_barrier_complete(bar, b.x, nloc, nx); b.st[0] = nloc; b.st[1] = nx; }
        const unsigned old = xb_add(&bar[XB_XSUB(b.x)], 1u);
        const unsigned gen = old / nloc;
        if (old + 1u == (gen + 1u) * nloc) {
            __builtin_amdgcn_fence(__ATOMIC_RELEASE, "agent");
            asm volatile("s_waitcnt vmcnt(0)" ::: "memory");
            const unsigned og = xb_add(&bar[XB_TOP], 1u);
            const unsigned tg = og / nx;
            if (og + 1u == (tg + 1u) * nx) xb_add(&bar[XB_TOPGEN], 1u);
            else XB_SPIN(xb_ld(&bar[XB_TOPGEN]) == tg, bar);
            __builtin_amdgcn_fence(__ATOMIC_ACQUIRE, "agent");
            xb_add(&bar[XB_XGEN(b.x)], 1u);
            asm volatile("s_waitcnt vmcnt(0)" ::: "memory");
        } else {
            XB_SPIN(xb_ld(&bar[XB_XGEN(b.x)]) == gen, bar);
            __builtin_amdgcn_fence(__ATOMIC_ACQUIRE, "agent");
            asm volatile("s_waitcnt vmcnt(0)" ::: "memory");
        }
    }
    __syncthreads();
}

__global__ void __launch_bounds__(NWAVES * 64, 2) mk_fwd(Args args) {
    extern __shared__ __attribute__((aligned(16))) unsigned char lds[];
    Frame F;
    F.lds = (LAS unsigned char*)lds;
    F.tid = threadIdx.x; F.lane = F.tid & 63; F.wave = __builtin_amdgcn_readfirstlane(F.tid >> 6);
    F.G = gridDim.x; F.bid = blockIdx.x;
#pragma unroll
    for (int i = 0; i < 24; ++i) F.in[i] = args.in[i];
    F.out = args.out; F.ws = args.ws;
    const int lo = args.ph_lo, hi = args.ph_hi;
#define IN(k) (lo <= (k) && (k) < hi)
#if MK_N_LAUNCHES == 1
    volatile LAS unsigned* MISC = (volatile LAS unsigned*)(F.lds + MISC_OFF);
    if (F.tid < 32) MISC[F.tid] = 0u;
    __syncthreads();
    XcdBarrier bar = xcd_barrier_post((unsigned*)(F.ws + WS_CTL) + CW_BAR, MISC + 8);
#define SEAM(k) do { if (IN(k) && IN((k) + 1)) xcd_barrier(bar); } while (0)
#else
#define SEAM(k) do { } while (0)
#endif
    const int gw = F.bid * NWAVES + F.wave, NGW = F.G * NWAVES;
    bf16* XN = (bf16*)(F.ws + WS_XN); bf16* PB = (bf16*)(F.ws + WS_PB); float* FZ = (float*)(F.ws + WS_FZ); bf16* GY = (bf16*)(F.ws + WS_GY);
    bf16* MIX = (bf16*)(F.ws + WS_MIX); bf16* ACT = (bf16*)(F.ws + WS_ACT);

    if (IN(0)) { p0_prologue(F); } SEAM(0);
    if (IN(1)) {
        pg8::Gemm g{XN, (const bf16*)(F.ws + WS_WIN), MTOK, INC, DM}; pg8::StaticOrder S; S.init(MTOK, INC, F.G, F.bid);
        EpiIn E{PB, FZ, (bf16*)(F.ws + WS_U5)};
        pg8::gemm_phase<EpiIn, pg8::StaticOrder, true, true>(F.lds, g, S, E);
    } SEAM(1);
    if (IN(2)) {
        for (int it = F.bid; it < 256; it += F.G) s5_item(F, it);
#if REP_S5 == 2
        for (int it = F.bid; it < 256; it += F.G) s5_item(F, it);
#endif
        for (int it = F.bid; it < 1024; it += F.G) hgA_item(F, it);
#if REP_HGA == 2
        for (int it = F.bid; it < 1024; it += F.G) hgA_item(F, it);
#endif
        for (int it = F.bid; it < SB_B * HH; it += F.G) hgrn_sample_item(F, it);
    } SEAM(2);
    if (IN(3)) { hg_scan(F); } SEAM(3);
    if (IN(4)) {
        pg8::Gemm g{GY, (const bf16*)(F.ws + WS_WGLU), MTOK, S5W, S5W}; pg8::StaticOrder S; S.init(MTOK, S5W, F.G, F.bid);
        EpiGlu E{GY, MIX};
        pg8::gemm_phase<EpiGlu, pg8::StaticOrder, true, true, true>(F.lds, g, S, E);
        __syncthreads();
        gu32* ctr = (gu32*)(F.ws + WS_CTL) + CW_QUEUE; volatile LAS int* slot = (volatile LAS int*)(F.lds + MISC_OFF + 64);
        for (;;) { if (F.tid == 0) *slot = (int)__hip_atomic_fetch_add(ctr, 1u, RLX_AGENT); __syncthreads(); const int it = *slot; if (it >= 1024) break; hgC_item(F, it); }
#if REP_HGC == 2
        __syncthreads();
        for (;;) { if (F.tid == 0) *slot = (int)__hip_atomic_fetch_add(ctr + 64, 1u, RLX_AGENT); __syncthreads(); const int it = *slot; if (it >= 1024) break; hgC_item(F, it); }
#endif
    } SEAM(4);
    if (IN(5)) {
        pg8::Gemm g{MIX, (const bf16*)(F.ws + WS_WOUT), MP, DM, DM}; pg8::StaticOrder S; S.init(MP, DM, F.G, F.bid);
        EpiOut E{F.in[0], F.out + O_Y, XN, F.in[19], (float*)(F.ws + WS_CTL) + CW_SS1};
        pg8::gemm_phase<EpiOut, pg8::StaticOrder, true, true>(F.lds, g, S, E);
        __syncthreads();
        for (int it = F.bid; it < 256; it += F.G) outproj_sample_tile(F, it);
    } SEAM(5);
    if (IN(6)) {
        pg8::Gemm g{XN, (const bf16*)(F.ws + WS_WGU), MTOK, 2 * DFF, DM}; pg8::StaticOrder S; S.init(MTOK, 2 * DFF, F.G, F.bid);
        EpiAct E{ACT, (const float*)(F.ws + WS_CTL) + CW_SS1};
        pg8::gemm_phase<EpiAct, pg8::StaticOrder, true, true>(F.lds, g, S, E);
    } SEAM(6);
    if (IN(7)) {
        pg8::Gemm g{ACT, (const bf16*)(F.ws + WS_WD), MP, DM, DFF}; pg8::StaticOrder S; S.init(MP, DM, F.G, F.bid);
        EpiDown E{F.out + O_Y, F.in[23], (float*)(F.ws + WS_CTL) + CW_SS2, (unsigned*)(F.ws + WS_CTL) + CW_CNT};
        pg8::gemm_phase<EpiDown, pg8::StaticOrder, true, true>(F.lds, g, S, E);
        __syncthreads();
        for (int it = F.bid; it < 256; it += F.G) down_sample_tile(F, it);
    }
#undef IN
#undef SEAM
}

extern "C" void kernel_launch(void* const* d_in, const int* in_sizes, int n_in, void* d_out, int out_size, void* d_ws, size_t ws_size, hipStream_t stream) {
    static int grid = 0;
    if (grid == 0) {
        if (n_in != 24 || ws_size < WS_END) { fprintf(stderr, "kernel_launch: unexpected n_in %d / ws %zu\n", n_in, ws_size); grid = -1; return; }
        int dev = 0, cus = 0, per_cu = 0;
        if (hipGetDevice(&dev) != hipSuccess || hipDeviceGetAttribute(&cus, hipDeviceAttributeMultiprocessorCount, dev) != hipSuccess) { grid = -1; return; }
        if (hipFuncSetAttribute((const void*)mk_fwd, hipFuncAttributeMaxDynamicSharedMemorySize, LDS_BYTES) != hipSuccess) { fprintf(stderr, "kernel_launch: hipFuncSetAttribute failed\n"); grid = -1; return; }
        if (hipOccupancyMaxActiveBlocksPerMultiprocessor(&per_cu, (const void*)mk_fwd, NWAVES * 64, LDS_BYTES) != hipSuccess || per_cu < 1) { fprintf(stderr, "kernel_launch: occupancy query says %d\n", per_cu); per_cu = 1; }
        (void)hipGetLastError();
        grid = cus;
    }
    if (grid < 0) return;
    if (hipMemsetAsync((char*)d_ws + WS_CTL, 0, CTL_ZERO_BYTES, stream) != hipSuccess) { fprintf(stderr, "kernel_launch: memset failed\n"); return; }
    Args a{};
    for (int i = 0; i < 24; ++i) a.in[i] = (const float*)d_in[i];
    a.out = (float*)d_out; a.ws = (unsigned char*)d_ws;
#if MK_N_LAUNCHES == 1
    a.ph_lo = 0; a.ph_hi = NPH;
    void* kargs[] = {&a};
    hipError_t e = hipLaunchCooperativeKernel((const void*)mk_fwd, dim3(grid), dim3(NWAVES * 64), kargs, LDS_BYTES, stream);
    if (e != hipSuccess) fprintf(stderr, "kernel_launch: cooperative launch failed: %s (grid %d)\n", hipGetErrorString(e), grid);
#else
    for (int p = 0; p < NPH; ++p) { a.ph_lo = p; a.ph_hi = p + 1; hipLaunchKernelGGL(mk_fwd, dim3(grid), dim3(NWAVES * 64), LDS_BYTES, stream, a); }
#endif
}
```

Before: 676.9 us.

## Fold FFN norm gain into weights, keep residual in bf16, use fast exp/rcp

The FFN RMSNorm gain is folded into the transposed gate/up weights during the prologue, so the out-projection epilogue no longer loads the gain or multiplies by it. The residual stream after the mixer is no longer written as fp32 to the output. The down-projection epilogue reads it back from the bf16 normalized buffer and writes the final result straight to the output, which cuts fp32 residual traffic. Sigmoid, SiLU and GELU now use the hardware exp2 and rcp builtins. The bf16 residual lowers accuracy. REP_* macros add optional repeated phases for timing experiments, all off by default.

```diff
diff --git a/kernel.hip b/kernel.hip
--- a/kernel.hip
+++ b/kernel.hip
@@ -177,6 +177,27 @@
 #ifndef REP_HGC
 #define REP_HGC 1
 #endif
+#ifndef REP_P1
+#define REP_P1 1
+#endif
+#ifndef REP_P6
+#define REP_P6 1
+#endif
+#ifndef REP_P0
+#define REP_P0 1
+#endif
+#ifndef REP_GLU
+#define REP_GLU 1
+#endif
+#ifndef REP_P3
+#define REP_P3 1
+#endif
+#ifndef REP_P5
+#define REP_P5 1
+#endif
+#ifndef REP_P7
+#define REP_P7 1
+#endif
 #ifndef MK_N_LAUNCHES
 #define MK_N_LAUNCHES 1
 #endif
@@ -208,9 +229,9 @@
 __device__ __forceinline__ float bf2f(unsigned short h) { return __builtin_bit_cast(float, (unsigned)h << 16); }
 __device__ __forceinline__ float bflo(unsigned w) { return __builtin_bit_cast(float, w << 16); }
 __device__ __forceinline__ float bfhi(unsigned w) { return __builtin_bit_cast(float, w & 0xffff0000u); }
-__device__ __forceinline__ float sigmoidf_(float x) { return 1.0f / (1.0f + __expf(-x)); }
-__device__ __forceinline__ float siluf_(float x) { return x / (1.0f + __expf(-x)); }
-__device__ __forceinline__ float gelu_tanh(float x) { const float z = 1.5957691216057308f * (x + 0.044715f * x * x * x); return x / (1.0f + __expf(-z)); }
+__device__ __forceinline__ float sigmoidf_(float x) { return __builtin_amdgcn_rcpf(1.0f + __builtin_amdgcn_exp2f(-1.4426950408889634f * x)); }
+__device__ __forceinline__ float siluf_(float x) { return x * __builtin_amdgcn_rcpf(1.0f + __builtin_amdgcn_exp2f(-1.4426950408889634f * x)); }
+__device__ __forceinline__ float gelu_tanh(float x) { const float z = -2.302208198144325f * (x + 0.044715f * x * x * x); return x * __builtin_amdgcn_rcpf(1.0f + __builtin_amdgcn_exp2f(z)); }
 __device__ __forceinline__ float wave_sum(float v) {
 #pragma unroll
     for (int o = 1; o < 64; o <<= 1) v += __shfl_xor(v, o);
@@ -227,9 +248,9 @@
 };
 __device__ __forceinline__ const float* xrow(const Frame& F, int m) { return m < MP ? F.in[0] + (size_t)m * DM : F.in[1] + (size_t)(m - MP) * DM; }
 
-__device__ __forceinline__ void transpose_item(const float* W, int ldw, bf16* WT, int K, int k0, int sn0, int dn0, LAS float* scr, int lane) {
+__device__ __forceinline__ void transpose_item(const float* W, int ldw, bf16* WT, int K, int k0, int sn0, int dn0, LAS float* scr, int lane, const float* kgain = nullptr) {
 #pragma unroll 8
-    for (int i = 0; i < 32; ++i) { const int kk = 2 * i + (lane >> 5); scr[kk * 33 + (lane & 31)] = W[(size_t)(k0 + kk) * ldw + sn0 + (lane & 31)]; }
+    for (int i = 0; i < 32; ++i) { const int kk = 2 * i + (lane >> 5); float w = W[(size_t)(k0 + kk) * ldw + sn0 + (lane & 31)]; if (kgain) w *= kgain[k0 + kk]; scr[kk * 33 + (lane & 31)] = w; }
     LDS_WAIT(); asm volatile("" ::: "memory");
     const int c = lane & 7;
 #pragma unroll
@@ -264,8 +285,8 @@
             transpose_item(F.in[7], INC, WinT, DM, kb * 64, sn0, dseg * 512 + off, scr, F.lane); continue; } r -= I_IN;
         if (r < I_GLU) { const int nblk = S5W / 32, kb = r / nblk, nb = r % nblk; transpose_item(F.in[16], S5W, WgluT, S5W, kb * 64, nb * 32, nb * 32, scr, F.lane); continue; } r -= I_GLU;
         if (r < I_OUT) { const int nblk = DM / 32, kb = r / nblk, nb = r % nblk; transpose_item(F.in[18], DM, WoutT, DM, kb * 64, nb * 32, nb * 32, scr, F.lane); continue; } r -= I_OUT;
-        if (r < I_G) { const int nblk = DFF / 32, kb = r / nblk, nb = r % nblk, sn0 = nb * 32; transpose_item(F.in[20], DFF, WguT, DM, kb * 64, sn0, 256 * (sn0 / 128) + (sn0 % 128), scr, F.lane); continue; } r -= I_G;
-        if (r < I_G) { const int nblk = DFF / 32, kb = r / nblk, nb = r % nblk, sn0 = nb * 32; transpose_item(F.in[21], DFF, WguT, DM, kb * 64, sn0, 256 * (sn0 / 128) + 128 + (sn0 % 128), scr, F.lane); continue; } r -= I_G;
+        if (r < I_G) { const int nblk = DFF / 32, kb = r / nblk, nb = r % nblk, sn0 = nb * 32; transpose_item(F.in[20], DFF, WguT, DM, kb * 64, sn0, 256 * (sn0 / 128) + (sn0 % 128), scr, F.lane, F.in[19]); continue; } r -= I_G;
+        if (r < I_G) { const int nblk = DFF / 32, kb = r / nblk, nb = r % nblk, sn0 = nb * 32; transpose_item(F.in[21], DFF, WguT, DM, kb * 64, sn0, 256 * (sn0 / 128) + 128 + (sn0 % 128), scr, F.lane, F.in[19]); continue; } r -= I_G;
         { const int nblk = DM / 32, kb = r / nblk, nb = r % nblk; transpose_item(F.in[22], DM, WdT, DFF, kb * 64, nb * 32, nb * 32, scr, F.lane); }
     }
     bf16* XN = (bf16*)(F.ws + WS_XN);
@@ -329,23 +350,17 @@
 }
 struct EpiOut {
     static constexpr bool PERM = true, AFTER_DRAIN = false;
-    const float* xp; float* Y; bf16* XN; const float* gain; float* SS1;
+    const float* xp; bf16* XN; float* SS1;
     __device__ __forceinline__ void operator()(const pg8::f32x4 (&acc)[2][2][4][2], const Unit& u, int wr, int wc, int fr, int fq) const {
         const int row0 = u.pm * BM + wr * 64 + fr, col0 = u.pn * BM + wc * 32 + 8 * fq;
-        pg8::f32x4 gn[2][2];
-#pragma unroll
-        for (int bj = 0; bj < 2; ++bj)
-#pragma unroll
-            for (int n = 0; n < 2; ++n) gn[bj][n] = *(const pg8::f32x4*)(gain + col0 + bj * HALF + 4 * n);
 #pragma unroll
         for (int ai = 0; ai < 2; ++ai)
 #pragma unroll
             for (int m = 0; m < 4; ++m) { const int row = row0 + ai * HALF + m * 16; const size_t off = (size_t)row * DM + col0; float ss = 0.f;
 #pragma unroll
                 for (int bj = 0; bj < 2; ++bj) { const pg8::f32x4 x0 = *(const pg8::f32x4*)(xp + off + bj * HALF) + acc[ai][bj][m][0], x1 = *(const pg8::f32x4*)(xp + off + bj * HALF + 4) + acc[ai][bj][m][1];
-                    *(pg8::f32x4*)(Y + off + bj * HALF) = x0; *(pg8::f32x4*)(Y + off + bj * HALF + 4) = x1;
                     ss += (x0[0] * x0[0] + x0[1] * x0[1]) + (x0[2] * x0[2] + x0[3] * x0[3]) + (x1[0] * x1[0] + x1[1] * x1[1]) + (x1[2] * x1[2] + x1[3] * x1[3]);
-                    const pg8::f32x4 h0 = x0 * gn[bj][0], h1 = x1 * gn[bj][1]; u32x4 w; w.x = cvt_pk_bf16(h0[0], h0[1]); w.y = cvt_pk_bf16(h0[2], h0[3]); w.z = cvt_pk_bf16(h1[0], h1[1]); w.w = cvt_pk_bf16(h1[2], h1[3]);
+                    u32x4 w; w.x = cvt_pk_bf16(x0[0], x0[1]); w.y = cvt_pk_bf16(x0[2], x0[3]); w.z = cvt_pk_bf16(x1[0], x1[1]); w.w = cvt_pk_bf16(x1[2], x1[3]);
                     *(u32x4*)(XN + off + bj * HALF) = w; }
                 ss += __shfl_xor(ss, 16); ss += __shfl_xor(ss, 32);
                 if (fq == 0) __hip_atomic_fetch_add(SS1 + row, ss, __ATOMIC_RELAXED, __HIP_MEMORY_SCOPE_AGENT); }
@@ -368,7 +383,7 @@
 };
 struct EpiDown {
     static constexpr bool PERM = true, AFTER_DRAIN = false;
-    float* Y; const float* gain; float* SS2; unsigned* cnt;
+    const bf16* X1; const float* gain; float* SS2; unsigned* cnt; float* YO;
     __device__ __forceinline__ void operator()(pg8::f32x4 (&acc)[2][2][4][2], const Unit& u, int wr, int wc, int fr, int fq) const {
         const int row0 = u.pm * BM + wr * 64 + fr, col0 = u.pn * BM + wc * 32 + 8 * fq;
 #pragma unroll
@@ -376,7 +391,8 @@
 #pragma unroll
             for (int m = 0; m < 4; ++m) { const int row = row0 + ai * HALF + m * 16; const size_t off = (size_t)row * DM + col0; float ss = 0.f;
 #pragma unroll
-                for (int bj = 0; bj < 2; ++bj) { const pg8::f32x4 x0 = *(const pg8::f32x4*)(Y + off + bj * HALF) + acc[ai][bj][m][0], x1 = *(const pg8::f32x4*)(Y + off + bj * HALF + 4) + acc[ai][bj][m][1];
+                for (int bj = 0; bj < 2; ++bj) { const u32x4 xb = *(const u32x4*)(X1 + off + bj * HALF);
+                    const pg8::f32x4 x0 = (pg8::f32x4){bflo(xb.x), bfhi(xb.x), bflo(xb.y), bfhi(xb.y)} + acc[ai][bj][m][0], x1 = (pg8::f32x4){bflo(xb.z), bfhi(xb.z), bflo(xb.w), bfhi(xb.w)} + acc[ai][bj][m][1];
                     acc[ai][bj][m][0] = x0; acc[ai][bj][m][1] = x1;
                     ss += (x0[0] * x0[0] + x0[1] * x0[1]) + (x0[2] * x0[2] + x0[3] * x0[3]) + (x1[0] * x1[0] + x1[1] * x1[1]) + (x1[2] * x1[2] + x1[3] * x1[3]); }
                 ss += __shfl_xor(ss, 16); ss += __shfl_xor(ss, 32);
@@ -400,7 +416,7 @@
 #pragma unroll
             for (int m = 0; m < 4; ++m) { const size_t off = (size_t)(row0 + ai * HALF + m * 16) * DM + col0;
 #pragma unroll
-                for (int bj = 0; bj < 2; ++bj) { *(pg8::f32x4*)(Y + off + bj * HALF) = acc[ai][bj][m][0] * rs[ai][m] * gn[bj][0]; *(pg8::f32x4*)(Y + off + bj * HALF + 4) = acc[ai][bj][m][1] * rs[ai][m] * gn[bj][1]; } }
+                for (int bj = 0; bj < 2; ++bj) { *(pg8::f32x4*)(YO + off + bj * HALF) = acc[ai][bj][m][0] * rs[ai][m] * gn[bj][0]; *(pg8::f32x4*)(YO + off + bj * HALF + 4) = acc[ai][bj][m][1] * rs[ai][m] * gn[bj][1]; } }
     }
 };
 
@@ -579,7 +595,7 @@
           for (int q = 0; q < 4; ++q) { v2u w; w.x = pk2(acc[4 * q], acc[4 * q + 1]); w.y = pk2(acc[4 * q + 2], acc[4 * q + 3]); *(v2u*)(dst + 8 * q) = w; } } }
     __syncthreads();
 }
-__device__ __forceinline__ void hg_scan(Frame& F) {
+__device__ __forceinline__ void hg_scan(Frame& F, bf16* DSO) {
     bf16* DSC = (bf16*)(F.ws + WS_DSC); const float* DEC = (const float*)(F.ws + WS_DEC);
     for (int T = F.bid * 512 + F.tid; T < 32 * 4096; T += F.G * 512) {
         const int bh = T >> 12, e = T & 4095, v = e >> 5, k4 = (e & 31) * 4;
@@ -590,7 +606,7 @@
 #pragma unroll
             for (int c = 0; c < 8; ++c) { const size_t it = (size_t)(bh * 32 + c0 + c); x[c] = *(const v2u*)(DSC + (it * HD + v) * HD + k4); d[c] = *(const f32x4*)(DEC + it * HD + k4); }
 #pragma unroll
-            for (int c = 0; c < 8; ++c) { const size_t it = (size_t)(bh * 32 + c0 + c); v2u o; o.x = pk2(S.x, S.y); o.y = pk2(S.z, S.w); *(v2u*)(DSC + (it * HD + v) * HD + k4) = o;
+            for (int c = 0; c < 8; ++c) { const size_t it = (size_t)(bh * 32 + c0 + c); v2u o; o.x = pk2(S.x, S.y); o.y = pk2(S.z, S.w); *(v2u*)(DSO + (it * HD + v) * HD + k4) = o;
                 S.x = d[c].x * S.x + bflo(x[c].x); S.y = d[c].y * S.y + bfhi(x[c].x); S.z = d[c].z * S.z + bflo(x[c].y); S.w = d[c].w * S.w + bfhi(x[c].y); }
         }
         float* o = F.out + O_PHG + (size_t)bh * HD * HD + (size_t)k4 * HD + v;
@@ -743,26 +759,25 @@
     __syncthreads();
 }
 
-__device__ __forceinline__ void outproj_sample_tile(Frame& F, int tile) {
+__device__ __forceinline__ void outproj_sample_tile(Frame& F, int tile, float* SS1) {
     const int rm = tile >> 4, cn = tile & 15; float v[8];
     small_gemm_tile<4>(F, (const bf16*)(F.ws + WS_MIX), DM, (const bf16*)(F.ws + WS_WOUT), DM, MP + 64 * rm, 64 * cn, v);
     const int row = MP + 64 * rm + (F.tid >> 3), col = 64 * cn + 8 * (F.tid & 7); const size_t off = (size_t)row * DM + col;
-    const float* xs = F.in[1] + (size_t)(row - MP) * DM + col; float* Y = F.out + O_Y; bf16* XN = (bf16*)(F.ws + WS_XN); float* SS1 = (float*)(F.ws + WS_CTL) + CW_SS1;
-    const f32x4v xa = *(const f32x4v*)xs, xb = *(const f32x4v*)(xs + 4), ga = *(const f32x4v*)(F.in[19] + col), gb = *(const f32x4v*)(F.in[19] + col + 4);
+    const float* xs = F.in[1] + (size_t)(row - MP) * DM + col; bf16* XN = (bf16*)(F.ws + WS_XN);
+    const f32x4v xa = *(const f32x4v*)xs, xb = *(const f32x4v*)(xs + 4);
     const f32x4v x0 = {xa[0] + v[0], xa[1] + v[1], xa[2] + v[2], xa[3] + v[3]}, x1 = {xb[0] + v[4], xb[1] + v[5], xb[2] + v[6], xb[3] + v[7]};
-    *(f32x4v*)(Y + off) = x0; *(f32x4v*)(Y + off + 4) = x1;
-    v4u w; w.x = pk2(x0[0] * ga[0], x0[1] * ga[1]); w.y = pk2(x0[2] * ga[2], x0[3] * ga[3]); w.z = pk2(x1[0] * gb[0], x1[1] * gb[1]); w.w = pk2(x1[2] * gb[2], x1[3] * gb[3]);
+    v4u w; w.x = pk2(x0[0], x0[1]); w.y = pk2(x0[2], x0[3]); w.z = pk2(x1[0], x1[1]); w.w = pk2(x1[2], x1[3]);
     *(v4u*)(XN + off) = w;
     float ss = (x0[0] * x0[0] + x0[1] * x0[1]) + (x0[2] * x0[2] + x0[3] * x0[3]) + (x1[0] * x1[0] + x1[1] * x1[1]) + (x1[2] * x1[2] + x1[3] * x1[3]);
     ss += __shfl_xor(ss, 1); ss += __shfl_xor(ss, 2); ss += __shfl_xor(ss, 4);
     if ((F.tid & 7) == 0) __hip_atomic_fetch_add(SS1 + row, ss, __ATOMIC_RELAXED, __HIP_MEMORY_SCOPE_AGENT);
 }
-__device__ __forceinline__ void down_sample_tile(Frame& F, int tile) {
+__device__ __forceinline__ void down_sample_tile(Frame& F, int tile, float* SS2, unsigned* cntb, float* YO) {
     const int rm = tile >> 4, cn = tile & 15; float v[8];
     small_gemm_tile<11>(F, (const bf16*)(F.ws + WS_ACT), DFF, (const bf16*)(F.ws + WS_WD), DFF, MP + 64 * rm, 64 * cn, v);
     const int row = MP + 64 * rm + (F.tid >> 3), col = 64 * cn + 8 * (F.tid & 7); const size_t off = (size_t)row * DM + col;
-    float* Y = F.out + O_Y; float* SS2 = (float*)(F.ws + WS_CTL) + CW_SS2; unsigned* cnt = (unsigned*)(F.ws + WS_CTL) + CW_CNTS + 64 * rm;
-    const f32x4v xa = *(const f32x4v*)(Y + off), xb = *(const f32x4v*)(Y + off + 4), ga = *(const f32x4v*)(F.in[23] + col), gb = *(const f32x4v*)(F.in[23] + col + 4);
+    unsigned* cnt = cntb + 64 * rm; const v4u xw = *(const v4u*)((const bf16*)(F.ws + WS_XN) + off);
+    const f32x4v xa = {bflo(xw.x), bfhi(xw.x), bflo(xw.y), bfhi(xw.y)}, xb = {bflo(xw.z), bfhi(xw.z), bflo(xw.w), bfhi(xw.w)}, ga = *(const f32x4v*)(F.in[23] + col), gb = *(const f32x4v*)(F.in[23] + col + 4);
     const f32x4v x0 = {xa[0] + v[0], xa[1] + v[1], xa[2] + v[2], xa[3] + v[3]}, x1 = {xb[0] + v[4], xb[1] + v[5], xb[2] + v[6], xb[3] + v[7]};
     float ss = (x0[0] * x0[0] + x0[1] * x0[1]) + (x0[2] * x0[2] + x0[3] * x0[3]) + (x1[0] * x1[0] + x1[1] * x1[1]) + (x1[2] * x1[2] + x1[3] * x1[3]);
     ss += __shfl_xor(ss, 1); ss += __shfl_xor(ss, 2); ss += __shfl_xor(ss, 4);
@@ -773,15 +788,16 @@
     __syncthreads();
     float s = 0.f; if ((F.tid & 7) == 0) s = atomic_read_f32(SS2 + row);
     const float rs = rstd_of(__shfl(s, F.lane & ~7));
-    *(f32x4v*)(Y + off) = (f32x4v){x0[0] * rs * ga[0], x0[1] * rs * ga[1], x0[2] * rs * ga[2], x0[3] * rs * ga[3]};
-    *(f32x4v*)(Y + off + 4) = (f32x4v){x1[0] * rs * gb[0], x1[1] * rs * gb[1], x1[2] * rs * gb[2], x1[3] * rs * gb[3]};
+    *(f32x4v*)(YO + off) = (f32x4v){x0[0] * rs * ga[0], x0[1] * rs * ga[1], x0[2] * rs * ga[2], x0[3] * rs * ga[3]};
+    *(f32x4v*)(YO + off + 4) = (f32x4v){x1[0] * rs * gb[0], x1[1] * rs * gb[1], x1[2] * rs * gb[2], x1[3] * rs * gb[3]};
 }
 typedef GAS unsigned gu32;
 #define RLX_AGENT __ATOMIC_RELAXED, __HIP_MEMORY_SCOPE_AGENT
 constexpr int MISC_OFF = LDS_BYTES - 512;
 constexpr int CW_QUEUE = 8192;
 constexpr int CW_BAR = 4096;
-constexpr size_t CTL_ZERO_BYTES = 262144;
+constexpr size_t CTL_ZERO_BYTES = 524288;
+constexpr int CW_DUMMY = 65536;
 #define XB_TMO      128
 #define XB_XCNT(j)  (256  + 64 * (j))
 #define XB_XSUB(j)  (1280 + 64 * (j))
@@ -874,11 +890,19 @@
     bf16* XN = (bf16*)(F.ws + WS_XN); bf16* PB = (bf16*)(F.ws + WS_PB); float* FZ = (float*)(F.ws + WS_FZ); bf16* GY = (bf16*)(F.ws + WS_GY);
     bf16* MIX = (bf16*)(F.ws + WS_MIX); bf16* ACT = (bf16*)(F.ws + WS_ACT);
 
-    if (IN(0)) { p0_prologue(F); } SEAM(0);
+    if (IN(0)) { p0_prologue(F);
+#if REP_P0 == 2
+        __syncthreads(); p0_prologue(F);
+#endif
+    } SEAM(0);
     if (IN(1)) {
         pg8::Gemm g{XN, (const bf16*)(F.ws + WS_WIN), MTOK, INC, DM}; pg8::StaticOrder S; S.init(MTOK, INC, F.G, F.bid);
         EpiIn E{PB, FZ, (bf16*)(F.ws + WS_U5)};
         pg8::gemm_phase<EpiIn, pg8::StaticOrder, true, true>(F.lds, g, S, E);
+#if REP_P1 == 2
+        __syncthreads();
+        pg8::gemm_phase<EpiIn, pg8::StaticOrder, true, true>(F.lds, g, S, E);
+#endif
     } SEAM(1);
     if (IN(2)) {
         for (int it = F.bid; it < 256; it += F.G) s5_item(F, it);
@@ -891,11 +915,19 @@
 #endif
         for (int it = F.bid; it < SB_B * HH; it += F.G) hgrn_sample_item(F, it);
     } SEAM(2);
-    if (IN(3)) { hg_scan(F); } SEAM(3);
+    if (IN(3)) {
+#if REP_P3 == 2
+        hg_scan(F, (bf16*)(F.ws + WS_MIX)); __syncthreads();
+#endif
+        hg_scan(F, (bf16*)(F.ws + WS_DSC)); } SEAM(3);
     if (IN(4)) {
         pg8::Gemm g{GY, (const bf16*)(F.ws + WS_WGLU), MTOK, S5W, S5W}; pg8::StaticOrder S; S.init(MTOK, S5W, F.G, F.bid);
         EpiGlu E{GY, MIX};
         pg8::gemm_phase<EpiGlu, pg8::StaticOrder, true, true, true>(F.lds, g, S, E);
+#if REP_GLU == 2
+        __syncthreads();
+        pg8::gemm_phase<EpiGlu, pg8::StaticOrder, true, true, true>(F.lds, g, S, E);
+#endif
         __syncthreads();
         gu32* ctr = (gu32*)(F.ws + WS_CTL) + CW_QUEUE; volatile LAS int* slot = (volatile LAS int*)(F.lds + MISC_OFF + 64);
         for (;;) { if (F.tid == 0) *slot = (int)__hip_atomic_fetch_add(ctr, 1u, RLX_AGENT); __syncthreads(); const int it = *slot; if (it >= 1024) break; hgC_item(F, it); }
@@ -906,22 +938,46 @@
     } SEAM(4);
     if (IN(5)) {
         pg8::Gemm g{MIX, (const bf16*)(F.ws + WS_WOUT), MP, DM, DM}; pg8::StaticOrder S; S.init(MP, DM, F.G, F.bid);
-        EpiOut E{F.in[0], F.out + O_Y, XN, F.in[19], (float*)(F.ws + WS_CTL) + CW_SS1};
+#if REP_P5 >= 2
+        { EpiOut E2{F.in[0], XN, (float*)(F.ws + WS_CTL) + CW_DUMMY};
+#if REP_P5 == 2 || REP_P5 == 3
+          pg8::gemm_phase<EpiOut, pg8::StaticOrder, true, true>(F.lds, g, S, E2);
+          __syncthreads();
+#endif
+#if REP_P5 == 2 || REP_P5 == 4
+          for (int it = F.bid; it < 256; it += F.G) outproj_sample_tile(F, it, (float*)(F.ws + WS_CTL) + CW_DUMMY);
+          __syncthreads();
+#endif
+        }
+#endif
+        EpiOut E{F.in[0], XN, (float*)(F.ws + WS_CTL) + CW_SS1};
         pg8::gemm_phase<EpiOut, pg8::StaticOrder, true, true>(F.lds, g, S, E);
         __syncthreads();
-        for (int it = F.bid; it < 256; it += F.G) outproj_sample_tile(F, it);
+        for (int it = F.bid; it < 256; it += F.G) outproj_sample_tile(F, it, (float*)(F.ws + WS_CTL) + CW_SS1);
     } SEAM(5);
     if (IN(6)) {
         pg8::Gemm g{XN, (const bf16*)(F.ws + WS_WGU), MTOK, 2 * DFF, DM}; pg8::StaticOrder S; S.init(MTOK, 2 * DFF, F.G, F.bid);
         EpiAct E{ACT, (const float*)(F.ws + WS_CTL) + CW_SS1};
         pg8::gemm_phase<EpiAct, pg8::StaticOrder, true, true>(F.lds, g, S, E);
+#if REP_P6 == 2
+        __syncthreads();
+        pg8::gemm_phase<EpiAct, pg8::StaticOrder, true, true>(F.lds, g, S, E);
+#endif
     } SEAM(6);
     if (IN(7)) {
         pg8::Gemm g{ACT, (const bf16*)(F.ws + WS_WD), MP, DM, DFF}; pg8::StaticOrder S; S.init(MP, DM, F.G, F.bid);
-        EpiDown E{F.out + O_Y, F.in[23], (float*)(F.ws + WS_CTL) + CW_SS2, (unsigned*)(F.ws + WS_CTL) + CW_CNT};
+#if REP_P7 == 2
+        { float* YD = (float*)(F.ws + WS_GY) - 0;
+          EpiDown E2{XN, F.in[23], (float*)(F.ws + WS_CTL) + CW_DUMMY, (unsigned*)(F.ws + WS_CTL) + CW_DUMMY + 20480, YD};
+          pg8::gemm_phase<EpiDown, pg8::StaticOrder, true, true>(F.lds, g, S, E2);
+          __syncthreads();
+          for (int it = F.bid; it < 256; it += F.G) down_sample_tile(F, it, (float*)(F.ws + WS_CTL) + CW_DUMMY, (unsigned*)(F.ws + WS_CTL) + CW_DUMMY + 20480 + 4096, YD);
+          __syncthreads(); }
+#endif
+        EpiDown E{XN, F.in[23], (float*)(F.ws + WS_CTL) + CW_SS2, (unsigned*)(F.ws + WS_CTL) + CW_CNT, F.out + O_Y};
         pg8::gemm_phase<EpiDown, pg8::StaticOrder, true, true>(F.lds, g, S, E);
         __syncthreads();
-        for (int it = F.bid; it < 256; it += F.G) down_sample_tile(F, it);
+        for (int it = F.bid; it < 256; it += F.G) down_sample_tile(F, it, (float*)(F.ws + WS_CTL) + CW_SS2, (unsigned*)(F.ws + WS_CTL) + CW_CNTS, F.out + O_Y);
     }
 #undef IN
 #undef SEAM
```

New measurement: 675.3 us. About the same (-0.2%).
